# Kernel tuning notes

Measured on AMD Instinct MI355X. Metric: run time of the kernel, lower is better.

The kernel has to match this reference:

```python
"""Hybrid chunk-causal streaming-encoder trunk, DEPTH consecutive residual layers.

Inputs : x (BATCH, SEQ, D_MODEL) float32 plus all learned parameters (per-layer stacks).
Output : (BATCH, SEQ, D_MODEL), the residual stream after DEPTH layers, with the meta tokens dropped.

The 16 learned meta tokens are prepended, so the working length is L = N_META + SEQ.
Even layers: pre-RMSNorm -> ONE combined input projection whose columns are split between
  [RG-LRU recurrent branch | RG-LRU GeLU gate | FoX q | FoX k | FoX v | FoX forget logits].
  The head-group outputs are concatenated and passed through ONE output projection. Then pre-RMSNorm -> SwiGLU.
Odd layers : pre-RMSNorm -> multi-scale retention (chunkwise-recurrent form, chunk-causal), then pre-RMSNorm -> SwiGLU.
"""
import jax, jax.numpy as jnp
from jax import lax

D_MODEL = 4096
BATCH = 4
SEQ = 4096
DEPTH = 2

CHUNK = 64
N_META = 16
Q_BLOCK = 128
RMS_EPS = 1e-6

LRU_WIDTH = D_MODEL // 2
LRU_BLOCKS = 16
LRU_BLOCK_DIM = LRU_WIDTH // LRU_BLOCKS
CONV_WIDTH = 4
LRU_C = 8.0
FOX_HEADS = 16
FOX_HEAD_DIM = (D_MODEL // 2) // FOX_HEADS
FOX_WIDTH = FOX_HEADS * FOX_HEAD_DIM
AB_IN = 2 * LRU_WIDTH + 3 * FOX_WIDTH + FOX_HEADS
AB_MIX = LRU_WIDTH + FOX_WIDTH

RET_HEADS = 16
RET_QK_DIM = D_MODEL // RET_HEADS
RET_V_DIM = 2 * D_MODEL // RET_HEADS
RET_QK_WIDTH = RET_HEADS * RET_QK_DIM
RET_V_WIDTH = RET_HEADS * RET_V_DIM
RET_IN = 2 * RET_QK_WIDTH + 2 * RET_V_WIDTH
ROPE_BASE = 10000.0

D_FF = -(-8 * D_MODEL // (3 * 256)) * 256

N_EVEN = (DEPTH + 1) // 2
N_ODD = DEPTH // 2


def rms_norm(x, g):
    xf = x.astype(jnp.float32)
    y = xf * lax.rsqrt(jnp.mean(xf * xf, axis=-1, keepdims=True) + RMS_EPS)
    return (y * g.astype(jnp.float32)).astype(x.dtype)


def swiglu(x, w_gate, w_up, w_down):
    return (jax.nn.silu(x @ w_gate) * (x @ w_up)) @ w_down


def causal_depthwise_conv(x, w, b):
    L = x.shape[1]
    K = w.shape[0]
    xp = jnp.pad(x, ((0, 0), (K - 1, 0), (0, 0)))
    y = b
    for j in range(K):
        y = y + xp[:, j:j + L] * w[j]
    return y


def rg_lru(x, w_a, b_a, w_x, b_x, lam):
    Bsz, L, C = x.shape
    xb = x.reshape(Bsz, L, LRU_BLOCKS, LRU_BLOCK_DIM)
    r = jax.nn.sigmoid(jnp.einsum('blnc,ncd->blnd', xb, w_a).reshape(Bsz, L, C) + b_a)
    i = jax.nn.sigmoid(jnp.einsum('blnc,ncd->blnd', xb, w_x).reshape(Bsz, L, C) + b_x)
    log_a = -LRU_C * jax.nn.softplus(-lam.astype(jnp.float32)) * r.astype(jnp.float32)
    a = jnp.exp(log_a)
    gated_x = jnp.sqrt(-jnp.expm1(2.0 * log_a)) * (i * x).astype(jnp.float32)

    def combine(p, q):
        a1, b1 = p
        a2, b2 = q
        return a1 * a2, a2 * b1 + b2

    _, h = lax.associative_scan(combine, (a, gated_x), axis=1)
    return h.astype(x.dtype)


def forgetting_attention(q, k, v, f_logit):
    Bsz, L, H, Dh = q.shape
    log_f = jax.nn.log_sigmoid(f_logit.astype(jnp.float32))
    cum = jnp.cumsum(log_f, axis=1).transpose(0, 2, 1)
    n_blocks = -(-L // Q_BLOCK)
    pad = n_blocks * Q_BLOCK - L
    qp = jnp.pad(q, ((0, 0), (0, pad), (0, 0), (0, 0)))
    cq = jnp.pad(cum, ((0, 0), (0, 0), (0, pad)))
    scale = Dh ** -0.5
    key_pos = jnp.arange(L)

    def block(i):
        start = i * Q_BLOCK
        qb = lax.dynamic_slice_in_dim(qp, start, Q_BLOCK, axis=1)
        cb = lax.dynamic_slice_in_dim(cq, start, Q_BLOCK, axis=2)
        s = jnp.einsum('bqhd,bkhd->bhqk', qb, k).astype(jnp.float32) * scale
        s = s + cb[..., None] - cum[:, :, None, :]
        qpos = start + jnp.arange(Q_BLOCK)
        s = jnp.where(key_pos[None, :] <= qpos[:, None], s, -jnp.inf)
        p = jax.nn.softmax(s, axis=-1).astype(v.dtype)
        return jnp.einsum('bhqk,bkhd->bqhd', p, v)

    out = lax.map(block, jnp.arange(n_blocks))
    out = out.transpose(1, 0, 2, 3, 4).reshape(Bsz, n_blocks * Q_BLOCK, H, Dh)
    return out[:, :L]


def lru_fox_mixer(h, w_in, b_f, conv_w, conv_b, w_a, b_a, w_x, b_x, lam, q_norm, k_norm, w_out):
    Bsz, L, _ = h.shape
    z = h @ w_in
    cuts = [LRU_WIDTH, 2 * LRU_WIDTH, 2 * LRU_WIDTH + FOX_WIDTH,
            2 * LRU_WIDTH + 2 * FOX_WIDTH, 2 * LRU_WIDTH + 3 * FOX_WIDTH]
    x_lru, gate, q, k, v, f = jnp.split(z, cuts, axis=-1)
    x_lru = causal_depthwise_conv(x_lru, conv_w, conv_b)
    y_lru = rg_lru(x_lru, w_a, b_a, w_x, b_x, lam) * jax.nn.gelu(gate)
    q = rms_norm(q.reshape(Bsz, L, FOX_HEADS, FOX_HEAD_DIM), q_norm)
    k = rms_norm(k.reshape(Bsz, L, FOX_HEADS, FOX_HEAD_DIM), k_norm)
    v = v.reshape(Bsz, L, FOX_HEADS, FOX_HEAD_DIM)
    y_fox = forgetting_attention(q, k, v, f + b_f).reshape(Bsz, L, FOX_WIDTH)
    return jnp.concatenate([y_lru, y_fox.astype(y_lru.dtype)], axis=-1) @ w_out


def rotary(x, pos):
    half = x.shape[-1] // 2
    inv = ROPE_BASE ** (-jnp.arange(half, dtype=jnp.float32) / half)
    ang = pos[:, None].astype(jnp.float32) * inv[None, :]
    cos = jnp.cos(ang)[None, :, None, :]
    sin = jnp.sin(ang)[None, :, None, :]
    xf = x.astype(jnp.float32)
    x1, x2 = xf[..., :half], xf[..., half:]
    return jnp.concatenate([x1 * cos - x2 * sin, x1 * sin + x2 * cos], axis=-1).astype(x.dtype)


def retention_mixer(h, w_in, ret_norm, w_out):
    Bsz, L, _ = h.shape
    z = h @ w_in
    q, k, v, g = jnp.split(z, [RET_QK_WIDTH, 2 * RET_QK_WIDTH, 2 * RET_QK_WIDTH + RET_V_WIDTH], axis=-1)
    pos = jnp.arange(L)
    q = rotary(q.reshape(Bsz, L, RET_HEADS, RET_QK_DIM), pos)
    k = rotary(k.reshape(Bsz, L, RET_HEADS, RET_QK_DIM), pos) * (RET_QK_DIM ** -0.5)
    v = v.reshape(Bsz, L, RET_HEADS, RET_V_DIM)
    lead = (-N_META) % CHUNK
    padw = ((0, 0), (lead, 0), (0, 0), (0, 0))
    Lp = L + lead
    n_chunks = Lp // CHUNK

    def to_chunks(t):
        return jnp.pad(t, padw).reshape(Bsz, n_chunks, CHUNK, RET_HEADS, -1).transpose(1, 0, 3, 2, 4)

    qc, kc, vc = to_chunks(q), to_chunks(k), to_chunks(v)
    log_gamma = jnp.log(1.0 - 2.0 ** (-5.0 - jnp.arange(RET_HEADS, dtype=jnp.float32)))
    idx = jnp.arange(CHUNK, dtype=jnp.float32)
    intra_decay = jnp.exp(log_gamma[:, None, None] * jnp.abs(idx[:, None] - idx[None, :]))
    q_decay = jnp.exp(log_gamma[:, None] * (idx + 1.0))[..., None]
    k_decay = jnp.exp(log_gamma[:, None] * (CHUNK - 1.0 - idx))[..., None]
    chunk_decay = jnp.exp(log_gamma * CHUNK)[:, None, None]

    def step(S, inp):
        qb, kb, vb = inp
        s = jnp.einsum('bhcd,bhmd->bhcm', qb, kb) * intra_decay
        o = jnp.einsum('bhcm,bhme->bhce', s, vb) + jnp.einsum('bhcd,bhde->bhce', qb * q_decay, S)
        S = S * chunk_decay + jnp.einsum('bhmd,bhme->bhde', kb * k_decay, vb)
        return S, o

    S0 = jnp.zeros((Bsz, RET_HEADS, RET_QK_DIM, RET_V_DIM), jnp.float32)
    _, o = lax.scan(step, S0, (qc, kc, vc))
    o = o.transpose(1, 0, 3, 2, 4).reshape(Bsz, Lp, RET_HEADS, RET_V_DIM)[:, lead:]
    o = rms_norm(o, ret_norm.reshape(RET_HEADS, RET_V_DIM)).reshape(Bsz, L, RET_V_WIDTH).astype(h.dtype)
    return (jax.nn.silu(g) * o) @ w_out


def setup_inputs(seed: int = 0) -> dict:
    key = jax.random.key(seed)
    ks = jax.random.split(key, 24)
    f32 = jnp.float32

    def nrm(k, shape, fan_in):
        return jax.random.normal(k, shape, f32) * (fan_in ** -0.5)

    def gain(k, shape):
        return 1.0 + 0.01 * jax.random.normal(k, shape, f32)

    def small(k, shape):
        return 0.01 * jax.random.normal(k, shape, f32)

    a0 = jax.random.uniform(ks[11], (N_EVEN, LRU_WIDTH), f32, 0.9, 0.999)
    p = a0 ** (1.0 / LRU_C)
    lam = jnp.log(p) - jnp.log1p(-p)
    return {
        "x": jax.random.normal(ks[0], (BATCH, SEQ, D_MODEL), f32),
        "meta_tokens": jax.random.normal(ks[1], (N_META, D_MODEL), f32),
        "ab_norm": gain(ks[2], (N_EVEN, D_MODEL)),
        "ab_w_in": nrm(ks[3], (N_EVEN, D_MODEL, AB_IN), D_MODEL),
        "ab_b_f": 2.0 + 0.1 * jax.random.normal(ks[4], (N_EVEN, FOX_HEADS), f32),
        "ab_conv_w": nrm(ks[5], (N_EVEN, CONV_WIDTH, LRU_WIDTH), CONV_WIDTH),
        "ab_conv_b": small(ks[6], (N_EVEN, LRU_WIDTH)),
        "ab_w_a": nrm(ks[7], (N_EVEN, LRU_BLOCKS, LRU_BLOCK_DIM, LRU_BLOCK_DIM), LRU_BLOCK_DIM),
        "ab_b_a": small(ks[8], (N_EVEN, LRU_WIDTH)),
        "ab_w_x": nrm(ks[9], (N_EVEN, LRU_BLOCKS, LRU_BLOCK_DIM, LRU_BLOCK_DIM), LRU_BLOCK_DIM),
        "ab_b_x": small(ks[10], (N_EVEN, LRU_WIDTH)),
        "ab_lambda": lam,
        "ab_q_norm": gain(ks[12], (N_EVEN, FOX_HEAD_DIM)),
        "ab_k_norm": gain(ks[13], (N_EVEN, FOX_HEAD_DIM)),
        "ab_w_out": nrm(ks[14], (N_EVEN, AB_MIX, D_MODEL), AB_MIX),
        "c_norm": gain(ks[15], (N_ODD, D_MODEL)),
        "c_w_in": nrm(ks[16], (N_ODD, D_MODEL, RET_IN), D_MODEL),
        "c_ret_norm": gain(ks[17], (N_ODD, RET_V_WIDTH)),
        "c_w_out": nrm(ks[18], (N_ODD, RET_V_WIDTH, D_MODEL), RET_V_WIDTH),
        "ffn_norm": gain(ks[19], (DEPTH, D_MODEL)),
        "ffn_w_gate": nrm(ks[20], (DEPTH, D_MODEL, D_FF), D_MODEL),
        "ffn_w_up": nrm(ks[21], (DEPTH, D_MODEL, D_FF), D_MODEL),
        "ffn_w_down": nrm(ks[22], (DEPTH, D_FF, D_MODEL), D_FF),
    }


def reference(x, meta_tokens, ab_norm, ab_w_in, ab_b_f, ab_conv_w, ab_conv_b, ab_w_a, ab_b_a,
              ab_w_x, ab_b_x, ab_lambda, ab_q_norm, ab_k_norm, ab_w_out, c_norm, c_w_in,
              c_ret_norm, c_w_out, ffn_norm, ffn_w_gate, ffn_w_up, ffn_w_down):
    Bsz = x.shape[0]
    meta = jnp.broadcast_to(meta_tokens[None].astype(x.dtype), (Bsz, N_META, D_MODEL))
    h = jnp.concatenate([meta, x], axis=1)
    for layer in range(DEPTH):
        j = layer // 2
        if layer % 2 == 0:
            h = h + lru_fox_mixer(rms_norm(h, ab_norm[j]), ab_w_in[j], ab_b_f[j], ab_conv_w[j],
                                  ab_conv_b[j], ab_w_a[j], ab_b_a[j], ab_w_x[j], ab_b_x[j],
                                  ab_lambda[j], ab_q_norm[j], ab_k_norm[j], ab_w_out[j])
        else:
            h = h + retention_mixer(rms_norm(h, c_norm[j]), c_w_in[j], c_ret_norm[j], c_w_out[j])
        h = h + swiglu(rms_norm(h, ffn_norm[layer]), ffn_w_gate[layer], ffn_w_up[layer], ffn_w_down[layer])
    return h[:, N_META:]
```

## Files before the change

### kernel.hip

```cpp
#include <hip/hip_runtime.h>
#include <cstdio>
#include <cstdint>
#ifndef MK_PER_PHASE
#define MK_PER_PHASE 0
#endif
constexpr int DM = 4096, NB = 4, SEQ = 4096, NMETA = 16, LSEQ = NMETA + SEQ;
constexpr int MTOK = NB * SEQ;
constexpr int MMETA = MTOK;
constexpr int MP = 65 * 256;
constexpr int LRU_W = 2048, FOX_H = 16, FOX_D = 128, AB_IN = 10256, AB_Z = 10240;
constexpr int RET_H = 16, RET_QK = 256, RET_V = 512, RET_IN = 24576, RET_VW = 8192;
constexpr int DFF = 11008;
constexpr float RMS_EPS = 1e-6f;
namespace pg8 {
#define PG8_LAS __attribute__((address_space(3)))
typedef unsigned short bf16_t;
typedef short bf16x8 __attribute__((ext_vector_type(8)));
typedef float f32x4 __attribute__((ext_vector_type(4)));
typedef unsigned u32x4 __attribute__((ext_vector_type(4)));
constexpr int BM = 256, BK = 64, HALF = 128, HTB = HALF * BK * 2  , STAGE_BYTES = 8 * HTB, NXCD = 8, WGM = 8;

__host__ __device__ __forceinline__ int lds_byte(int r, int c) { const int st = (r >> 4) * 2 + (c >> 5), rr = r & 15, cc = c & 31, ob = rr * 64 + cc * 2; return st * 1024 + (ob ^ (((ob >> 9) & 1) << 5)); }
__host__ __device__ __forceinline__ void stage_rc(int b, int& R, int& C) { const int st = b / 1024, sb = b % 1024, swz = sb ^ (((sb >> 9) & 1) << 5); R = (st >> 1) * 16 + swz / 64; C = (st & 1) * 32 + (swz % 64) / 2; }
__host__ __device__ __forceinline__ int perm32(int rho) { const int n = rho >> 4, i = rho & 15; return 8 * (i >> 2) + 4 * n + (i & 3); }

struct Unit { int pm, pn, kb, kn; };
struct Gemm { const bf16_t* A; const bf16_t* Bt; int M, N, K; };

struct StaticOrder {
    int nM, nN, nwg, G, c, ntk;
    __host__ __device__ void init(int M, int N, int K, int G_, int c_) { nM = M / BM; nN = N / BM; nwg = nM * nN; G = G_; c = c_; ntk = K / BK; }
    __host__ __device__ bool next(int i, Unit& u) const {
        const long L = (long)i * G + c; if (L >= nwg) return false;
        int wgid = (int)L; { const int q = nwg / NXCD, r = nwg % NXCD, xcd = wgid % NXCD, off = wgid / NXCD; wgid = (xcd < r ? xcd * (q + 1) : r * (q + 1) + (xcd - r) * q) + off; }
        const int nig = WGM * nN, gid = wgid / nig, fm = gid * WGM, gsz = (nM - fm) < WGM ? (nM - fm) : WGM;
        u.pm = fm + ((wgid % nig) % gsz); u.pn = (wgid % nig) / gsz; u.kb = 0; u.kn = ntk; return true;
    }
    __device__ __forceinline__ void a_ready(const Unit&) const {}
    __device__ __forceinline__ void done(const Unit&) const {}
};

struct SplitMetaOrder : StaticOrder {
    int nreg, nsplit; unsigned* ticket; volatile PG8_LAS unsigned* flag;
    __device__ void init2(int N, int K, int G_, int c_, unsigned* ticket_, volatile PG8_LAS unsigned* flag_) { init(64 * BM, N, K, G_, c_); nreg = nwg; nsplit = 16; ticket = ticket_; flag = flag_; }
    __device__ bool next(int i, Unit& u) const {
        const long L = (long)i * G + c;
        if (L < nreg) return StaticOrder::next(i, u);
        const int x = (int)(L - nreg); if (x >= nsplit * nN) return false;
        const int s = x % nsplit; u.pm = 64; u.pn = x / nsplit;
        const int base = (ntk / 2) / nsplit, rem = (ntk / 2) % nsplit;
        u.kb = 2 * (s * base + (s < rem ? s : rem)); u.kn = 2 * (base + (s < rem ? 1 : 0)); return true;
    }
    __device__ __forceinline__ void a_ready(const Unit&) const {}
    __device__ __forceinline__ void done(const Unit& u) const {
        if (u.pm == 64) { asm volatile("s_waitcnt vmcnt(0)" ::: "memory");
            if ((threadIdx.x & 63) == 0) { const unsigned old = __hip_atomic_fetch_add(ticket, 1u, __ATOMIC_RELAXED, __HIP_MEMORY_SCOPE_AGENT); if (old + 1u == (unsigned)(nsplit * nN * 8)) flag[0] = 1u; } }
    }
};
__device__ __forceinline__ unsigned cvt_pk_bf16(float lo, float hi) { unsigned r; asm volatile("v_cvt_pk_bf16_f32 %0, %1, %2" : "=v"(r) : "v"(lo), "v"(hi)); return r; }
__device__ __forceinline__ u32x4 pack8(const f32x4 a, const f32x4 b) { u32x4 w; w.x = cvt_pk_bf16(a[0], a[1]); w.y = cvt_pk_bf16(a[2], a[3]); w.z = cvt_pk_bf16(b[0], b[1]); w.w = cvt_pk_bf16(b[2], b[3]); return w; }
__device__ __forceinline__ float row_rstd(const float* ssq, int r) { return 1.0f / sqrtf(ssq[r] * (1.0f / 4096.0f) + RMS_EPS); }

struct EpiIn0 {
    static constexpr bool PERM = true, AFTER_DRAIN = false;
    bf16_t* Z; float* F; const float* ssq;
    __device__ __forceinline__ void operator()(const f32x4 (&acc)[2][2][4][2], const Unit& u, int wr, int wc, int fr, int fq) const {
        const int row0 = u.pm * BM + wr * 64 + fr;
        if (u.pn < 40) {
            const int col0 = u.pn * BM + wc * 32 + 8 * fq;
#pragma unroll
            for (int ai = 0; ai < 2; ++ai)
#pragma unroll
                for (int m = 0; m < 4; ++m) { const int r = row0 + ai * HALF + m * 16; const float rs = row_rstd(ssq, r); bf16_t* rowp = Z + (size_t)r * AB_Z + col0;
#pragma unroll
                    for (int bj = 0; bj < 2; ++bj) *(u32x4*)(rowp + bj * HALF) = pack8(acc[ai][bj][m][0] * rs, acc[ai][bj][m][1] * rs); }
        } else if (wc == 0 && fq < 2) {
#pragma unroll
            for (int ai = 0; ai < 2; ++ai)
#pragma unroll
                for (int m = 0; m < 4; ++m) { const int r = row0 + ai * HALF + m * 16; const float rs = row_rstd(ssq, r); float* fp = F + (size_t)r * 16 + 8 * fq;
                    *(f32x4*)(fp) = acc[ai][0][m][0] * rs; *(f32x4*)(fp + 4) = acc[ai][0][m][1] * rs; }
        }
    }
};
struct EpiRes {
    static constexpr bool PERM = true, AFTER_DRAIN = false;
    float* Htok; float* Hmeta; bf16_t* XB; float* ssq_out; int K_TILES;
    __device__ __forceinline__ void operator()(const f32x4 (&acc)[2][2][4][2], const Unit& u, int wr, int wc, int fr, int fq) const {
        const int row0 = u.pm * BM + wr * 64 + fr, col0 = u.pn * BM + wc * 32 + 8 * fq;
        if (u.pm == MTOK / BM && u.kn != K_TILES) {
            if (wr == 0) {
#pragma unroll
                for (int m = 0; m < 4; ++m) { float* hp = Hmeta + (size_t)(m * 16 + fr) * DM + col0;
#pragma unroll
                    for (int bj = 0; bj < 2; ++bj)
#pragma unroll
                        for (int n = 0; n < 2; ++n)
#pragma unroll
                            for (int j = 0; j < 4; ++j) atomicAdd(hp + bj * HALF + 4 * n + j, acc[0][bj][m][n][j]); } }
            return; }
        float* H = u.pm < MTOK / BM ? Htok : Hmeta - (size_t)MTOK * DM;
#pragma unroll
        for (int ai = 0; ai < 2; ++ai)
#pragma unroll
            for (int m = 0; m < 4; ++m) { const int r = row0 + ai * HALF + m * 16; float* hp = H + (size_t)r * DM + col0; bf16_t* xp = XB + (size_t)r * DM + col0; float s = 0.f;
#pragma unroll
                for (int bj = 0; bj < 2; ++bj) { const f32x4 v0 = *(const f32x4*)(hp + bj * HALF) + acc[ai][bj][m][0], v1 = *(const f32x4*)(hp + bj * HALF + 4) + acc[ai][bj][m][1];
                    *(f32x4*)(hp + bj * HALF) = v0; *(f32x4*)(hp + bj * HALF + 4) = v1; *(u32x4*)(xp + bj * HALF) = pack8(v0, v1);
                    s += (v0[0] * v0[0] + v0[1] * v0[1]) + (v0[2] * v0[2] + v0[3] * v0[3]) + (v1[0] * v1[0] + v1[1] * v1[1]) + (v1[2] * v1[2] + v1[3] * v1[3]); }
                s += __shfl_xor(s, 16); s += __shfl_xor(s, 32);
                if (fq == 0) atomicAdd(ssq_out + r, s);
                asm volatile("" ::: "memory"); }
    }
};
struct EpiFinal {
    static constexpr bool PERM = true, AFTER_DRAIN = false;
    float* OUT;
    __device__ __forceinline__ void operator()(const f32x4 (&acc)[2][2][4][2], const Unit& u, int wr, int wc, int fr, int fq) const {
        const int row0 = u.pm * BM + wr * 64 + fr, col0 = u.pn * BM + wc * 32 + 8 * fq;
#pragma unroll
        for (int ai = 0; ai < 2; ++ai)
#pragma unroll
            for (int m = 0; m < 4; ++m) { const int r = row0 + ai * HALF + m * 16; float* op = OUT + (size_t)r * DM + col0; const float* hp = op;
#pragma unroll
                for (int bj = 0; bj < 2; ++bj) { const f32x4 v0 = *(const f32x4*)(hp + bj * HALF) + acc[ai][bj][m][0], v1 = *(const f32x4*)(hp + bj * HALF + 4) + acc[ai][bj][m][1];
                    *(f32x4*)(op + bj * HALF) = v0; *(f32x4*)(op + bj * HALF + 4) = v1; }
                asm volatile("" ::: "memory"); }
    }
};
struct EpiGU {
    static constexpr bool PERM = true, AFTER_DRAIN = false;
    bf16_t* HID; const float* ssq;
    __device__ __forceinline__ void operator()(const f32x4 (&acc)[2][2][4][2], const Unit& u, int wr, int wc, int fr, int fq) const {
        const int row0 = u.pm * BM + wr * 64 + fr, col0 = u.pn * HALF + wc * 32 + 8 * fq;
#pragma unroll
        for (int ai = 0; ai < 2; ++ai)
#pragma unroll
            for (int m = 0; m < 4; ++m) { const int r = row0 + ai * HALF + m * 16; const float rs = row_rstd(ssq, r); f32x4 o[2];
#pragma unroll
                for (int n = 0; n < 2; ++n)
#pragma unroll
                    for (int j = 0; j < 4; ++j) { const float g = acc[ai][0][m][n][j] * rs, uu = acc[ai][1][m][n][j] * rs;
                        o[n][j] = g * uu * __builtin_amdgcn_rcpf(1.0f + __expf(-g)); }
                *(u32x4*)(HID + (size_t)r * DFF + col0) = pack8(o[0], o[1]); }
    }
};
struct EpiIn1 {
    static constexpr bool PERM = true, AFTER_DRAIN = false;
    bf16_t* Z; const float* ssq;
    __device__ __forceinline__ void operator()(const f32x4 (&acc)[2][2][4][2], const Unit& u, int wr, int wc, int fr, int fq) const {
        const int row0 = u.pm * BM + wr * 64 + fr, col0 = u.pn * BM + wc * 32 + 8 * fq;
        if (u.pn < 32) {
            const float sc = u.pn < 16 ? 1.0f : 0.0625f;
            float inv[2][4];
#pragma unroll
            for (int n = 0; n < 2; ++n)
#pragma unroll
                for (int j = 0; j < 4; ++j) inv[n][j] = exp2f(-(float)(wc * 32 + 8 * fq + 4 * n + j) * (13.287712379549449f / 128.0f));
#pragma unroll
            for (int ai = 0; ai < 2; ++ai)
#pragma unroll
                for (int m = 0; m < 4; ++m) { const int r = row0 + ai * HALF + m * 16; const float rs = row_rstd(ssq, r) * sc;
                    const float t = (float)(r < MTOK ? NMETA + (r & (SEQ - 1)) : ((r - MTOK) & 15));
                    f32x4 o1[2], o2[2];
#pragma unroll
                    for (int n = 0; n < 2; ++n)
#pragma unroll
                        for (int j = 0; j < 4; ++j) { const float x1 = acc[ai][0][m][n][j] * rs, x2 = acc[ai][1][m][n][j] * rs;
                            const float ang = t * inv[n][j]; float rev = ang * 0.15915494309189535f; rev = rev - floorf(rev);
                            const float c = __builtin_amdgcn_cosf(rev), s = __builtin_amdgcn_sinf(rev);
                            o1[n][j] = x1 * c - x2 * s; o2[n][j] = x1 * s + x2 * c; }
                    bf16_t* rowp = Z + (size_t)r * RET_IN + col0;
                    *(u32x4*)(rowp) = pack8(o1[0], o1[1]); *(u32x4*)(rowp + HALF) = pack8(o2[0], o2[1]); }
        } else {
#pragma unroll
            for (int ai = 0; ai < 2; ++ai)
#pragma unroll
                for (int m = 0; m < 4; ++m) { const int r = row0 + ai * HALF + m * 16; const float rs = row_rstd(ssq, r); bf16_t* rowp = Z + (size_t)r * RET_IN + col0;
#pragma unroll
                    for (int bj = 0; bj < 2; ++bj) *(u32x4*)(rowp + bj * HALF) = pack8(acc[ai][bj][m][0] * rs, acc[ai][bj][m][1] * rs); }
        }
    }
};

template <class Epi, class Sched, bool ALIGN_EPI = false, bool SP2 = false>
__device__ __forceinline__ void gemm_phase(PG8_LAS unsigned char* lds, const Gemm g, const Sched& S, const Epi& E) {
    const int tid = threadIdx.x, wid = __builtin_amdgcn_readfirstlane(tid >> 6), lane = tid & 63, wr = wid >> 2, wc = wid & 3, fr = lane & 15, fq = lane >> 4;
    const int K = g.K; int nt;
    unsigned voffA[2], voffB[2];
#pragma unroll
    for (int i = 0; i < 2; ++i) { int R, C; stage_rc(tid * 16 + i * 8192, R, C); const int Rb = Epi::PERM ? ((R & ~31) + perm32(R & 31)) : R;
        voffA[i] = (unsigned)(R * K + C) * 2u; voffB[i] = (unsigned)(Rb * K + C) * 2u; }
    const size_t kstep = (size_t)(BK * 2);
    const size_t hstep = (size_t)HALF * K * 2;
    const size_t tstep = 2 * hstep;
    const unsigned ldsw = (unsigned)wid * 1024u;
    const int aoff = lds_byte(wr * 64 + fr, fq * 8), boff = lds_byte(wc * 32 + fr, fq * 8);
#define PG8_SA(b, h) (((b) * 2 + (h)) * HTB)
#define PG8_SB(b, h) ((4 + (b) * 2 + (h)) * HTB)
#define PG8_STAGE(bufoff, gbase, voff) do { _Pragma("unroll") for (int _i = 0; _i < 2; ++_i) \
        __builtin_amdgcn_global_load_lds((const unsigned*)((const char*)(gbase) + (voff)[_i]), (PG8_LAS unsigned*)(lds + (bufoff) + ldsw + _i * 8192), 16, 0, 0); } while (0)
#define PG8_LDA(dst, b, h) do { _Pragma("unroll") for (int m = 0; m < 4; ++m) _Pragma("unroll") for (int k = 0; k < 2; ++k) dst[m][k] = *(const PG8_LAS bf16x8*)(lds + PG8_SA(b, h) + aoff + m * 2048 + k * 1024); } while (0)
#define PG8_LDB(dst, b, h) do { _Pragma("unroll") for (int n = 0; n < 2; ++n) _Pragma("unroll") for (int k = 0; k < 2; ++k) dst[n][k] = *(const PG8_LAS bf16x8*)(lds + PG8_SB(b, h) + boff + n * 2048 + k * 1024); } while (0)
#define PG8_MMA(ai, bj, At, Bt) do { __builtin_amdgcn_s_setprio(1); _Pragma("unroll") for (int m = 0; m < 4; ++m) _Pragma("unroll") for (int n = 0; n < 2; ++n) _Pragma("unroll") for (int k = 0; k < 2; ++k) \
        acc[ai][bj][m][n] = __builtin_amdgcn_mfma_f32_16x16x32_bf16(Bt[n][k], At[m][k], acc[ai][bj][m][n], 0, 0, 0); __builtin_amdgcn_s_setprio(0); } while (0)
#define PG8_WAIT_V(n) asm volatile("s_waitcnt vmcnt(" #n ")" ::: "memory")
#define PG8_WAIT_L(n) asm volatile("s_waitcnt lgkmcnt(" #n ")" ::: "memory")
#define PG8_BAR __builtin_amdgcn_s_barrier()
#define PG8_SCHED __builtin_amdgcn_sched_barrier(0)
    Unit cur, nxt; int ui = 0;
    if (!S.next(0, cur)) return;
    nt = cur.kn;
    f32x4 acc[2][2][4][2];
#pragma unroll
    for (int a = 0; a < 2; ++a)
#pragma unroll
        for (int b = 0; b < 2; ++b)
#pragma unroll
            for (int m = 0; m < 4; ++m)
#pragma unroll
                for (int n = 0; n < 2; ++n) acc[a][b][m][n] = (f32x4){0.f, 0.f, 0.f, 0.f};
    bf16x8 At[4][2], B0[2][2], B1[2][2];
    const char* cA = (const char*)g.A + (size_t)cur.pm * tstep + (size_t)cur.kb * kstep; const char* cB = (const char*)g.Bt + (size_t)cur.pn * tstep + (size_t)cur.kb * kstep;
    S.a_ready(cur);
    if constexpr (SP2) {
        PG8_STAGE(PG8_SB(0, 0), cB, voffB); PG8_STAGE(PG8_SB(0, 1), cB + hstep, voffB); PG8_STAGE(PG8_SA(0, 0), cA, voffA); PG8_STAGE(PG8_SA(0, 1), cA + hstep, voffA);
        if (wr == 1) PG8_BAR;
        PG8_WAIT_V(2); PG8_BAR;
        PG8_STAGE(PG8_SB(1, 0), cB + kstep, voffB); PG8_STAGE(PG8_SA(1, 0), cA + kstep, voffA); PG8_STAGE(PG8_SB(1, 1), cB + hstep + kstep, voffB);
        PG8_WAIT_V(6); PG8_BAR;
    } else {
        PG8_STAGE(PG8_SB(0, 0), cB, voffB); PG8_STAGE(PG8_SA(0, 0), cA, voffA); PG8_STAGE(PG8_SB(0, 1), cB + hstep, voffB); PG8_STAGE(PG8_SA(0, 1), cA + hstep, voffA);
        if (wr == 1) PG8_BAR;
        PG8_WAIT_V(4); PG8_BAR;
        PG8_STAGE(PG8_SB(1, 0), cB + kstep, voffB); PG8_STAGE(PG8_SA(1, 0), cA + kstep, voffA); PG8_STAGE(PG8_SB(1, 1), cB + hstep + kstep, voffB);
        PG8_WAIT_V(6); PG8_BAR;
    }
    for (;;) {
        const bool has_next = S.next(ui + 1, nxt);
        const char* nA = has_next ? (const char*)g.A + (size_t)nxt.pm * tstep + (size_t)nxt.kb * kstep : cA; const char* nB = has_next ? (const char*)g.Bt + (size_t)nxt.pn * tstep + (size_t)nxt.kb * kstep : cB;
        for (int t = 0; t < nt; t += 2) {
            const bool last = (t == nt - 2);
            const char* a1 = cA + (size_t)(t + 1) * kstep;
            const char* a2 = last ? nA : cA + (size_t)(t + 2) * kstep; const char* b2 = last ? nB : cB + (size_t)(t + 2) * kstep;
            const char* a3 = a2 + kstep; const char* b3 = b2 + kstep;
            if (last && has_next) S.a_ready(nxt);
            if constexpr (SP2) {
            PG8_LDB(B0, 0, 0); PG8_LDB(B1, 0, 1); PG8_SCHED; PG8_LDA(At, 0, 0); PG8_STAGE(PG8_SA(1, 1), a1 + hstep, voffA);
            PG8_WAIT_V(8); PG8_WAIT_L(0); PG8_BAR; PG8_MMA(0, 0, At, B0); PG8_MMA(0, 1, At, B1); PG8_BAR; PG8_SCHED;
            PG8_LDA(At, 0, 1); PG8_STAGE(PG8_SB(0, 0), b2, voffB); PG8_STAGE(PG8_SB(0, 1), b2 + hstep, voffB); PG8_STAGE(PG8_SA(0, 0), a2, voffA);
            PG8_WAIT_V(8); PG8_WAIT_L(0); PG8_BAR; PG8_MMA(1, 0, At, B0); PG8_MMA(1, 1, At, B1); PG8_BAR; PG8_SCHED;
            PG8_LDB(B0, 1, 0); PG8_LDB(B1, 1, 1); PG8_SCHED; PG8_LDA(At, 1, 0); PG8_STAGE(PG8_SA(0, 1), a2 + hstep, voffA);
            PG8_WAIT_V(8); PG8_WAIT_L(0); PG8_BAR; PG8_MMA(0, 0, At, B0); PG8_MMA(0, 1, At, B1); PG8_BAR; PG8_SCHED;
            PG8_LDA(At, 1, 1); PG8_STAGE(PG8_SB(1, 0), b3, voffB); PG8_STAGE(PG8_SB(1, 1), b3 + hstep, voffB); PG8_STAGE(PG8_SA(1, 0), a3, voffA);
            PG8_WAIT_V(8); PG8_WAIT_L(0); PG8_BAR; PG8_MMA(1, 0, At, B0); PG8_MMA(1, 1, At, B1); PG8_BAR; PG8_SCHED;
            } else {
            PG8_LDB(B0, 0, 0); PG8_SCHED; PG8_LDA(At, 0, 0); PG8_STAGE(PG8_SA(1, 1), a1 + hstep, voffA);
            PG8_WAIT_L(8); PG8_BAR; PG8_WAIT_L(0); PG8_MMA(0, 0, At, B0); PG8_BAR; PG8_SCHED;
            PG8_LDB(B1, 0, 1); PG8_STAGE(PG8_SB(0, 0), b2, voffB);
            PG8_BAR; PG8_WAIT_L(0); PG8_MMA(0, 1, At, B1); PG8_BAR;
            PG8_LDA(At, 0, 1); PG8_STAGE(PG8_SA(0, 0), a2, voffA);
            PG8_BAR; PG8_WAIT_L(0); PG8_MMA(1, 0, At, B0); PG8_BAR; PG8_SCHED;
            PG8_STAGE(PG8_SB(0, 1), b2 + hstep, voffB);
            PG8_WAIT_V(6); PG8_BAR; PG8_MMA(1, 1, At, B1); PG8_BAR;
            PG8_LDB(B0, 1, 0); PG8_SCHED; PG8_LDA(At, 1, 0); PG8_STAGE(PG8_SA(0, 1), a2 + hstep, voffA);
            PG8_WAIT_L(8); PG8_BAR; PG8_WAIT_L(0); PG8_MMA(0, 0, At, B0); PG8_BAR; PG8_SCHED;
            PG8_LDB(B1, 1, 1); PG8_STAGE(PG8_SB(1, 0), b3, voffB);
            PG8_BAR; PG8_WAIT_L(0); PG8_MMA(0, 1, At, B1); PG8_BAR;
            PG8_LDA(At, 1, 1); PG8_STAGE(PG8_SA(1, 0), a3, voffA);
            PG8_BAR; PG8_WAIT_L(0); PG8_MMA(1, 0, At, B0); PG8_BAR; PG8_SCHED;
            PG8_STAGE(PG8_SB(1, 1), b3 + hstep, voffB);
            PG8_WAIT_V(6); PG8_BAR; PG8_MMA(1, 1, At, B1); PG8_BAR;
            }
        }
        if constexpr (ALIGN_EPI) { if (wr == 0) PG8_BAR; }
        if constexpr (!Epi::AFTER_DRAIN) { E(acc, cur, wr, wc, fr, fq); S.done(cur); }
        if (!has_next) break;
#pragma unroll
        for (int a = 0; a < 2; ++a)
#pragma unroll
            for (int b = 0; b < 2; ++b)
#pragma unroll
                for (int m = 0; m < 4; ++m)
#pragma unroll
                    for (int n = 0; n < 2; ++n) acc[a][b][m][n] = (f32x4){0.f, 0.f, 0.f, 0.f};
        cur = nxt; cA = nA; cB = nB; ++ui; nt = cur.kn;
        if constexpr (ALIGN_EPI) { if (wr == 1) PG8_BAR; }
    }
    PG8_WAIT_V(0);
    if constexpr (!ALIGN_EPI) { if (wr == 0) PG8_BAR; }
    PG8_BAR;
    if constexpr (Epi::AFTER_DRAIN) { E.fused(acc, cur, wr, wc, fr, fq, lds, wid, lane); S.done(cur); }
#undef PG8_SA
#undef PG8_SB
#undef PG8_STAGE
#undef PG8_LDA
#undef PG8_LDB
#undef PG8_MMA
#undef PG8_WAIT_V
#undef PG8_WAIT_L
#undef PG8_BAR
#undef PG8_SCHED
}
}

constexpr size_t MiB = 1u << 20;
constexpr size_t WS_CTL = 0, CTL_ZERO_BYTES = 2 * MiB;
constexpr size_t WS_SSQ1 = 64 * 1024, WS_SSQ2 = 192 * 1024, WS_SSQ3 = 320 * 1024, WS_SSQO = 512 * 1024;
constexpr size_t WS_SSQ0 = 2 * MiB;
constexpr size_t WS_FBUF = 2 * MiB + 512 * 1024;
constexpr size_t WS_HMETA = 4 * MiB;
constexpr size_t WS_WIN0 = 8 * MiB, WS_WOUT0 = 90 * MiB, WS_WGU0 = 122 * MiB, WS_WD0 = 294 * MiB, WS_WIN1 = 380 * MiB, WS_WOUT1 = 572 * MiB, WS_WGU1 = 636 * MiB, WS_WD1 = 808 * MiB;
constexpr size_t WS_WAT = 894 * MiB, WS_WXT = WS_WAT + 512 * 1024;
constexpr size_t WS_XB = 896 * MiB, WS_Z = 1026 * MiB, WS_END = 1806 * MiB;
constexpr size_t WS_Y0 = WS_Z + 400 * MiB;
constexpr size_t WS_Y1 = 8 * MiB;
static_assert(WS_SSQO + (size_t)MP * 16 * 4 <= CTL_ZERO_BYTES && WS_FBUF + (size_t)MP * 16 * 4 <= WS_HMETA && WS_HMETA + (size_t)256 * DM * 4 <= WS_WIN0, "ctl map");
static_assert(WS_WIN0 + (size_t)41 * 256 * DM * 2 <= WS_WOUT0 && WS_WGU0 + (size_t)2 * DFF * DM * 2 <= WS_WD0 && WS_WD0 + (size_t)DM * DFF * 2 <= WS_WIN1 && WS_WIN1 + (size_t)RET_IN * DM * 2 <= WS_WOUT1, "weight map");
static_assert(WS_WOUT1 + (size_t)DM * RET_VW * 2 <= WS_WGU1 && WS_WGU1 + (size_t)2 * DFF * DM * 2 <= WS_WD1 && WS_WD1 + (size_t)DM * DFF * 2 <= WS_WAT, "weight map 2");
static_assert(WS_XB + (size_t)MP * DM * 2 <= WS_Z && WS_Z + (size_t)MP * RET_IN * 2 <= WS_END && WS_Z + (size_t)MP * AB_Z * 2 <= WS_Y0 && WS_Z + (size_t)MP * DFF * 2 <= WS_Y0 && WS_Y0 + (size_t)MP * DM * 2 <= WS_END && WS_Y1 + (size_t)MP * RET_VW * 2 <= WS_WD0, "activation map");
constexpr int CW_TMO = 0, CW_Q2 = 64, CW_TK3 = 256, CW_TK5 = 320, CW_BAR = 4096;
constexpr int RING_BYTES = 131072;
constexpr int LDS_BYTES = 147456;
constexpr int MISC_OFF = LDS_BYTES - 256;
constexpr int NWAVES = 8, NTHREADS = 512;
constexpr int NPHASES = 12;

#define GAS __attribute__((address_space(1)))
#define LAS __attribute__((address_space(3)))
typedef unsigned short bf16;
typedef unsigned v4u __attribute__((ext_vector_type(4)));
typedef unsigned v2u __attribute__((ext_vector_type(2)));
typedef float f32x4 __attribute__((ext_vector_type(4)));
typedef short bf16x8 __attribute__((ext_vector_type(8)));
typedef short bf16x4 __attribute__((ext_vector_type(4)));
typedef GAS unsigned gu32;
#define RLX_AGENT __ATOMIC_RELAXED, __HIP_MEMORY_SCOPE_AGENT
#define LDS_WAIT() asm volatile("s_waitcnt lgkmcnt(0)" ::: "memory")
#define VM_WAIT() asm volatile("s_waitcnt vmcnt(0)" ::: "memory")
__device__ __forceinline__ unsigned f2bf(float f) { unsigned u = __builtin_bit_cast(unsigned, f); return (u + 0x7fffu + ((u >> 16) & 1u)) >> 16; }
__device__ __forceinline__ unsigned pk2(float lo, float hi) { return pg8::cvt_pk_bf16(lo, hi); }
__device__ __forceinline__ float bflo(unsigned w) { return __builtin_bit_cast(float, w << 16); }
__device__ __forceinline__ float bfhi(unsigned w) { return __builtin_bit_cast(float, w & 0xffff0000u); }
__device__ __forceinline__ float bf2f(unsigned short h) { return __builtin_bit_cast(float, (unsigned)h << 16); }
__device__ __forceinline__ void unpack8(const v4u w, float (&f)[8]) { f[0] = bflo(w.x); f[1] = bfhi(w.x); f[2] = bflo(w.y); f[3] = bfhi(w.y); f[4] = bflo(w.z); f[5] = bfhi(w.z); f[6] = bflo(w.w); f[7] = bfhi(w.w); }
__device__ __forceinline__ v4u pack8f(const float (&f)[8]) { v4u w; w.x = pk2(f[0], f[1]); w.y = pk2(f[2], f[3]); w.z = pk2(f[4], f[5]); w.w = pk2(f[6], f[7]); return w; }
__device__ __forceinline__ int row_of(int b, int t) { return t < NMETA ? MMETA + NMETA * b + t : b * SEQ + (t - NMETA); }
__device__ __forceinline__ f32x4 mfma16(bf16x8 a, bf16x8 b, f32x4 c) { return __builtin_amdgcn_mfma_f32_16x16x32_bf16(a, b, c, 0, 0, 0); }

#define XB_TMO      128
#define XB_XCNT(j)  (256  + 64 * (j))
#define XB_XSUB(j)  (1280 + 64 * (j))
#define XB_XGEN(j)  (2304 + 64 * (j))
#define XB_TOP      3328
#define XB_TOPGEN   3392
#define XCD_BAR_WORDS 3456
#define XB_SPIN_CAP (1u << 22)

__device__ __forceinline__ unsigned xb_ld(unsigned* p)              { return __hip_atomic_load(p, __ATOMIC_RELAXED, __HIP_MEMORY_SCOPE_AGENT); }
__device__ __forceinline__ unsigned xb_add(unsigned* p, unsigned v) { return __hip_atomic_fetch_add(p, v, __ATOMIC_RELAXED, __HIP_MEMORY_SCOPE_AGENT); }
__device__ __forceinline__ unsigned xb_xcc_id() { return (unsigned)__builtin_amdgcn_s_getreg((3 << 11) | 20) & 0xFu; }
#define XB_SPIN(cond, bar) do { unsigned _sp = 0; while (cond) { __builtin_amdgcn_s_sleep(1); \
    if ((++_sp & 255u) == 0u) { if (xb_ld(&(bar)[XB_TMO])) break; if (_sp > XB_SPIN_CAP) { atomicAdd(&(bar)[XB_TMO], 1u); break; } } } } while (0)

struct XcdBarrier {
    unsigned* bar; unsigned x;
    volatile LAS unsigned* st;
};
__device__ __forceinline__ XcdBarrier xcd_barrier_post(unsigned* bar, volatile LAS unsigned* st) {
    XcdBarrier b; b.bar = bar; b.x = xb_xcc_id(); b.st = st;
    if (threadIdx.x == 0) (void)xb_add(&bar[XB_XCNT(b.x)], 1u);
    return b;
}
__device__ __forceinline__ void xcd_barrier_complete(unsigned* bar, unsigned x, unsigned& nloc, unsigned& nx) {
    const unsigned G = gridDim.x * gridDim.y * gridDim.z;
    unsigned sum, cnt, mine, sp = 0u;
    for (;;) {
        sum = 0u; cnt = 0u; mine = 0u;
#pragma unroll
        for (unsigned j = 0; j < 16; ++j) { const unsigned c = xb_ld(&bar[XB_XCNT(j)]); sum += c; cnt += (c > 0u) ? 1u : 0u; mine = (j == x) ? c : mine; }
        if (sum == G) break;
        __builtin_amdgcn_s_sleep(1);
        if ((++sp & 255u) == 0u) { if (xb_ld(&bar[XB_TMO])) break; if (sp > XB_SPIN_CAP) { atomicAdd(&bar[XB_TMO], 1u); break; } }
    }
    nloc = mine > 0u ? mine : 1u; nx = cnt > 0u ? cnt : 1u;
}
__device__ __forceinline__ void xcd_barrier(const XcdBarrier& b) {
    asm volatile("s_waitcnt vmcnt(0)" ::: "memory");
    __syncthreads();
    if (threadIdx.x == 0) {
        unsigned* bar = b.bar;
        __builtin_amdgcn_s_waitcnt(0);
        unsigned nloc = b.st[0], nx = b.st[1];
        if (nloc == 0u) { xcd_barrier_complete(bar, b.x, nloc, nx); b.st[0] = nloc; b.st[1] = nx; }
        const unsigned old = xb_add(&bar[XB_XSUB(b.x)], 1u);
        const unsigned gen = old / nloc;
        if (old + 1u == (gen + 1u) * nloc) {
            __builtin_amdgcn_fence(__ATOMIC_RELEASE, "agent");
            asm volatile("s_waitcnt vmcnt(0)" ::: "memory");
            const unsigned og = xb_add(&bar[XB_TOP], 1u);
            const unsigned tg = og / nx;
            if (og + 1u == (tg + 1u) * nx) xb_add(&bar[XB_TOPGEN], 1u);
            else XB_SPIN(xb_ld(&bar[XB_TOPGEN]) == tg, bar);
            __builtin_amdgcn_fence(__ATOMIC_ACQUIRE, "agent");
            xb_add(&bar[XB_XGEN(b.x)], 1u);
            asm volatile("s_waitcnt vmcnt(0)" ::: "memory");
        } else {
            XB_SPIN(xb_ld(&bar[XB_XGEN(b.x)]) == gen, bar);
            __builtin_amdgcn_fence(__ATOMIC_ACQUIRE, "agent");
            asm volatile("s_waitcnt vmcnt(0)" ::: "memory");
        }
    }
    __syncthreads();
}

struct Args { const float* in[23]; float* out; unsigned char* ws; int ph_lo, ph_hi; };
__device__ __forceinline__ float* h_row(float* out, unsigned char* ws, int r) { return r < MTOK ? out + (size_t)r * DM : (float*)(ws + WS_HMETA) + (size_t)(r - MTOK) * DM; }
struct Frame {
    LAS unsigned char* lds;
    volatile LAS unsigned* MISC;
    unsigned char* ws;
    int tid, lane, wave, G;
};
__device__ __forceinline__ float wave_sum(float v) {
#pragma unroll
    for (int o = 1; o < 64; o <<= 1) v += __shfl_xor(v, o);
    return v;
}

template <int MODE, int KCH>
__device__ __forceinline__ void p0_tr(const float* W, int K, int N, const float* gain, bf16* WT, LAS unsigned* tile, int item, int lane) {
    const int nnb = (N + 63) / 64, kc = item / nnb, nb = item - kc * nnb, k0 = kc * KCH, n0 = nb * 64;
    const int kq = lane >> 4, nq = lane & 15; const int n = n0 + 4 * nq; const bool ok = n < N;
    const float* src = W + (size_t)(k0 + 2 * kq) * N + (ok ? n : 0);
    const int nr = lane >> 3, kch = lane & 7;
#pragma unroll 1
    for (int sub = 0; sub < KCH / 64; ++sub) {
        const int kb = k0 + 64 * sub;
#pragma unroll
        for (int half = 0; half < 2; ++half) {
            f32x4 v[4][2];
#pragma unroll
            for (int i = 0; i < 4; ++i) { const float* p = src + (size_t)(64 * sub + 32 * half + 8 * i) * N; v[i][0] = *(const GAS f32x4*)p; v[i][1] = *(const GAS f32x4*)(p + N); }
#pragma unroll
            for (int i = 0; i < 4; ++i) { float g0 = 1.f, g1 = 1.f; if (gain) { g0 = gain[kb + 32 * half + 8 * i + 2 * kq]; g1 = gain[kb + 32 * half + 8 * i + 2 * kq + 1]; }
#pragma unroll
                for (int c = 0; c < 4; ++c) tile[(4 * nq + c) * 33 + 16 * half + 4 * i + kq] = pk2(v[i][0][c] * g0, v[i][1][c] * g1); }
        }
        LDS_WAIT(); asm volatile("" ::: "memory");
#pragma unroll
        for (int st = 0; st < 8; ++st) { const int row = 8 * st + nr; const LAS unsigned* tp = tile + row * 33 + 4 * kch;
            v4u o; o.x = tp[0]; o.y = tp[1]; o.z = tp[2]; o.w = tp[3];
            const int ng = n0 + row; const int drow = MODE == 0 ? ng : (MODE == 1 ? 256 * (ng >> 7) + (ng & 127) : 256 * (ng >> 7) + 128 + (ng & 127));
            if (ng < N) *(GAS v4u*)(WT + (size_t)drow * K + kb + 8 * kch) = o; }
        LDS_WAIT(); asm volatile("" ::: "memory");
    }
}
__device__ __forceinline__ void p0_row(Frame& F, const float* x, const float* meta, float* out, int r) {
    float* hrow = h_row(out, F.ws, r); bf16* xrow = (bf16*)(F.ws + WS_XB) + (size_t)r * DM;
    const float* src = r < MTOK ? x + (size_t)r * DM : meta + (size_t)((r - MTOK) & 15) * DM;
    const bool pad = r >= MTOK + NB * NMETA;
    float s = 0.f;
#pragma unroll 4
    for (int j = 0; j < 16; ++j) { const int e = (F.lane + 64 * j) * 4;
        f32x4 v = pad ? (f32x4){0.f, 0.f, 0.f, 0.f} : *(const GAS f32x4*)(src + e);
        s += (v.x * v.x + v.y * v.y) + (v.z * v.z + v.w * v.w);
        *(GAS f32x4*)(hrow + e) = v; v2u w; w.x = pk2(v.x, v.y); w.y = pk2(v.z, v.w); *(GAS v2u*)(xrow + e) = w; }
    s = wave_sum(s);
    if (F.lane == 0) ((float*)(F.ws + WS_SSQ0))[r] = s;
}
constexpr int P0_KC = 256;
constexpr int CV_G = 172 * (DM / P0_KC), CV_D = 64 * (DFF / P0_KC), CV_IN1 = 384 * (DM / P0_KC), CV_O1 = 64 * (RET_VW / P0_KC);
constexpr int CV_FINE = 2 * (2 * CV_G + CV_D) + CV_IN1 + CV_O1;
constexpr int CV_PER = 32, N_CONV = (CV_FINE + CV_PER - 1) / CV_PER;
struct ConvPtrs { const float *wg, *wu, *wd, *win1, *wo1, *fnorm, *cnorm; };
__device__ __forceinline__ void conv_fine_b2(unsigned char* ws, LAS unsigned* tile, const ConvPtrs P, int it, int lane) {
    int r = it;
    if (r < CV_G) { p0_tr<1, P0_KC>(P.wg, DM, DFF, P.fnorm, (bf16*)(ws + WS_WGU0), tile, r, lane); return; } r -= CV_G;
    if (r < CV_G) { p0_tr<2, P0_KC>(P.wu, DM, DFF, P.fnorm, (bf16*)(ws + WS_WGU0), tile, r, lane); return; } r -= CV_G;
    if (r < CV_D) { p0_tr<0, P0_KC>(P.wd, DFF, DM, nullptr, (bf16*)(ws + WS_WD0), tile, r, lane); return; } r -= CV_D;
    if (r < CV_IN1) { p0_tr<0, P0_KC>(P.win1, DM, RET_IN, P.cnorm, (bf16*)(ws + WS_WIN1), tile, r, lane); return; } r -= CV_IN1;
    if (r < CV_O1) { p0_tr<0, P0_KC>(P.wo1, RET_VW, DM, nullptr, (bf16*)(ws + WS_WOUT1), tile, r, lane); return; } r -= CV_O1;
    if (r < CV_G) { p0_tr<1, P0_KC>(P.wg + (size_t)DM * DFF, DM, DFF, P.fnorm + DM, (bf16*)(ws + WS_WGU1), tile, r, lane); return; } r -= CV_G;
    if (r < CV_G) { p0_tr<2, P0_KC>(P.wu + (size_t)DM * DFF, DM, DFF, P.fnorm + DM, (bf16*)(ws + WS_WGU1), tile, r, lane); return; } r -= CV_G;
    p0_tr<0, P0_KC>(P.wd + (size_t)DFF * DM, DFF, DM, nullptr, (bf16*)(ws + WS_WD1), tile, r, lane);
}
__device__ __forceinline__ void conv_item(unsigned char* ws, LAS unsigned char* ldsb, ConvPtrs P, int ci, int wave, int lane) {
    LAS unsigned* tile = (LAS unsigned*)(ldsb + wave * 8448);
    for (int k = wave; k < CV_PER; k += NWAVES) { const int it = __builtin_amdgcn_readfirstlane(ci * CV_PER + k); if (it < CV_FINE) conv_fine_b2(ws, tile, P, it, lane); }
}
__device__ __forceinline__ void p0_prologue(Frame& F, const Args& A) {
    const int gw = __builtin_amdgcn_readfirstlane(blockIdx.x * NWAVES + F.wave), NGW = F.G * NWAVES;
    unsigned char* ws = F.ws;
    constexpr int KC = P0_KC; LAS unsigned* tile = (LAS unsigned*)(F.lds + F.wave * 8448);
    constexpr int I_IN0 = 161 * (DM / KC), I_SQ = 64 * (DM / KC), I_BD = 16 * 2;
    constexpr int NITEMS = I_IN0 + I_SQ + 2 * I_BD;
    for (int it = gw; it < NITEMS; it += NGW) {
        int r = it;
        if (r < I_IN0) { p0_tr<0, KC>(A.in[3], DM, AB_IN, A.in[2], (bf16*)(ws + WS_WIN0), tile, r, F.lane); continue; } r -= I_IN0;
        if (r < I_SQ) { p0_tr<0, KC>(A.in[14], DM, DM, nullptr, (bf16*)(ws + WS_WOUT0), tile, r, F.lane); continue; } r -= I_SQ;
        if (r < I_BD) { const int blk = r >> 1; p0_tr<0, 128>(A.in[7] + (size_t)blk * 16384, 128, 128, nullptr, (bf16*)(ws + WS_WAT) + (size_t)blk * 16384, tile, r & 1, F.lane); continue; } r -= I_BD;
        { const int blk = r >> 1; p0_tr<0, 128>(A.in[9] + (size_t)blk * 16384, 128, 128, nullptr, (bf16*)(ws + WS_WXT) + (size_t)blk * 16384, tile, r & 1, F.lane); }
    }
    for (int m = gw; m < MP; m += NGW) p0_row(F, A.in[0], A.in[1], A.out, m);
}

__device__ __forceinline__ float sigmoidf_fast(float x) { return __builtin_amdgcn_rcpf(1.0f + __expf(-x)); }
__device__ __forceinline__ float gelu_tanh(float g) { const float z = 0.7978845608028654f * (g + 0.044715f * g * g * g); const float e = __expf(2.0f * z); return 0.5f * g * (2.0f - 2.0f * __builtin_amdgcn_rcpf(e + 1.0f)); }

constexpr int LRU_XA = 0, LRU_XA_STRIDE = 272, LRU_XF = 17408, LRU_XF_STRIDE = 132  , LRU_SA = 51200, LRU_SB = 83968, LRU_CARRY = 116736;
__device__ __forceinline__ void lru_item(Frame& F, const Args& A, int b, int n) {
    const bf16* z0 = (const bf16*)(F.ws + WS_Z); bf16* y0 = (bf16*)(F.ws + WS_Y0);
    const int tid = F.tid, lane = F.lane, w = F.wave, fr = lane & 15, fq = lane >> 4;
    LAS unsigned char* lds = F.lds;
    LAS float* XF = (LAS float*)(lds + LRU_XF); LAS float* SA = (LAS float*)(lds + LRU_SA); LAS float* SB = (LAS float*)(lds + LRU_SB); LAS float* CARRY = (LAS float*)(lds + LRU_CARRY);
    const int c8 = (tid & 15) * 8, r4 = tid >> 4;
    const int ch0 = n * 128 + c8;
    float cw[4][8], cb[8];
#pragma unroll
    for (int e = 0; e < 8; ++e) { cb[e] = A.in[6][ch0 + e];
#pragma unroll
        for (int j = 0; j < 4; ++j) cw[j][e] = A.in[5][j * LRU_W + ch0 + e]; }
    const int dch = n * 128 + 16 * w + fr;
    const float ba = A.in[8][dch], bx = A.in[10][dch];
    const float cneg = -8.0f * log1pf(expf(-A.in[11][dch]));
    bf16x8 bwa[4], bwx[4];
    { const bf16* wat = (const bf16*)(F.ws + WS_WAT) + ((size_t)n * 128 + 16 * w + fr) * 128 + 8 * fq; const bf16* wxt = (const bf16*)(F.ws + WS_WXT) + ((size_t)n * 128 + 16 * w + fr) * 128 + 8 * fq;
#pragma unroll
      for (int ks = 0; ks < 4; ++ks) { bwa[ks] = *(const bf16x8*)(wat + 32 * ks); bwx[ks] = *(const bf16x8*)(wxt + 32 * ks); } }
    if (tid < 128) CARRY[tid] = 0.f;
    for (int tau = 0; tau < 65; ++tau) {
        v4u gv[2];
#pragma unroll
        for (int q = 0; q < 2; ++q) {
            const int rr = r4 + 32 * q, t = 64 * tau + rr - 48;
            float xc[8];
#pragma unroll
            for (int e = 0; e < 8; ++e) xc[e] = cb[e];
            gv[q] = (v4u){0u, 0u, 0u, 0u};
            if (t >= 0) {
                gv[q] = *(const GAS v4u*)(z0 + (size_t)row_of(b, t) * AB_Z + LRU_W + ch0);
#pragma unroll
                for (int j = 0; j < 4; ++j) { const int tj = t - 3 + j;
                    if (tj >= 0) { const v4u xv = *(const GAS v4u*)(z0 + (size_t)row_of(b, tj) * AB_Z + ch0); float xf[8]; unpack8(xv, xf);
#pragma unroll
                        for (int e = 0; e < 8; ++e) xc[e] += cw[j][e] * xf[e]; } }
            }
            *(LAS v4u*)(lds + LRU_XA + rr * LRU_XA_STRIDE + c8 * 2) = pack8f(xc);
            *(LAS f32x4*)(XF + rr * LRU_XF_STRIDE + c8) = (f32x4){xc[0], xc[1], xc[2], xc[3]};
            *(LAS f32x4*)(XF + rr * LRU_XF_STRIDE + c8 + 4) = (f32x4){xc[4], xc[5], xc[6], xc[7]};
        }
        __syncthreads();
        f32x4 accr[4], acci[4];
#pragma unroll
        for (int m = 0; m < 4; ++m) { accr[m] = (f32x4){0.f, 0.f, 0.f, 0.f}; acci[m] = (f32x4){0.f, 0.f, 0.f, 0.f}; }
#pragma unroll
        for (int m = 0; m < 4; ++m)
#pragma unroll
            for (int ks = 0; ks < 4; ++ks) { const bf16x8 a = *(const LAS bf16x8*)(lds + LRU_XA + (16 * m + fr) * LRU_XA_STRIDE + (32 * ks + 8 * fq) * 2);
                accr[m] = mfma16(a, bwa[ks], accr[m]); acci[m] = mfma16(a, bwx[ks], acci[m]); }
#pragma unroll
        for (int m = 0; m < 4; ++m)
#pragma unroll
            for (int g = 0; g < 4; ++g) { const int rr = 16 * m + 4 * fq + g, d = 16 * w + fr;
                const float rg = sigmoidf_fast(accr[m][g] + ba), ig = sigmoidf_fast(acci[m][g] + bx);
                const float la = cneg * rg; const float av = __expf(la); const float mult = sqrtf(fmaxf(1.0f - __expf(2.0f * la), 0.f));
                float bv = mult * (ig * XF[rr * LRU_XF_STRIDE + d]);
                if (tau == 0 && rr < 48) bv = 0.f;
                SA[rr * 128 + d] = av; SB[rr * 128 + d] = bv; }
        __syncthreads();
        if (tid < 128) { float h = CARRY[tid];
#pragma unroll 8
            for (int rr = 0; rr < 64; ++rr) { h = SA[rr * 128 + tid] * h + SB[rr * 128 + tid]; SB[rr * 128 + tid] = h; }
            CARRY[tid] = h; }
        __syncthreads();
#pragma unroll
        for (int q = 0; q < 2; ++q) {
            const int rr = r4 + 32 * q, t = 64 * tau + rr - 48;
            if (t >= 0) { float gf[8], o[8]; unpack8(gv[q], gf);
                const f32x4 h0 = *(const LAS f32x4*)(SB + rr * 128 + c8), h1 = *(const LAS f32x4*)(SB + rr * 128 + c8 + 4);
#pragma unroll
                for (int e = 0; e < 4; ++e) { o[e] = h0[e] * gelu_tanh(gf[e]); o[e + 4] = h1[e] * gelu_tanh(gf[e + 4]); }
                *(GAS v4u*)(y0 + (size_t)row_of(b, t) * DM + ch0) = pack8f(o); }
        }
    }
    __syncthreads();
}

constexpr int AT_KT = 0, AT_STRIDE = 272, AT_VN = 17408, AT_CUM = 34816, AT_SCAN = 52224;
__device__ __forceinline__ float log_sigmoid(float x) { return fminf(x, 0.f) - log1pf(__expf(-fabsf(x))); }
__device__ __forceinline__ void attn_item(Frame& F, const Args& A, int b, int h, int j) {
    const bf16* z0 = (const bf16*)(F.ws + WS_Z); bf16* y0 = (bf16*)(F.ws + WS_Y0); const float* fbuf = (const float*)(F.ws + WS_FBUF);
    const int tid = F.tid, lane = F.lane, w = F.wave, fr = lane & 15, fq = lane >> 4;
    LAS unsigned char* lds = F.lds;
    LAS float* CUM = (LAS float*)(lds + AT_CUM); LAS float* SCAN = (LAS float*)(lds + AT_SCAN);
    constexpr float LOG2E = 1.4426950408889634f;
    const int nT = NMETA + 256 * j;
    { const float bf_h = A.in[4][h];
      float loc[9]; float run = 0.f;
#pragma unroll
      for (int e = 0; e < 9; ++e) { const int t = 9 * tid + e; float v = 0.f; if (t < nT) v = log_sigmoid(fbuf[(size_t)row_of(b, t) * 16 + h] + bf_h); run += v; loc[e] = run; }
      float inc = run;
#pragma unroll
      for (int o = 1; o < 64; o <<= 1) { const float t = __shfl_up(inc, o); if (lane >= o) inc += t; }
      if (lane == 63) SCAN[w] = inc;
      __syncthreads();
      float off = inc - run;
      for (int k = 0; k < w; ++k) off += SCAN[k];
#pragma unroll
      for (int e = 0; e < 9; ++e) { const int t = 9 * tid + e; if (t < nT) CUM[t + 240] = (off + loc[e]) * LOG2E; }
      if (tid < 240) CUM[tid] = 0.f;
      __syncthreads(); }
    bf16x8 qf[2][4]; float bq[2];
    const int ubase = 256 * j + 32 * w;
#pragma unroll
    for (int m = 0; m < 2; ++m) {
        const int u = ubase + 16 * m + fr; const int t = u - 240; const int r = row_of(b, t < 0 ? 0 : t);
        const bf16* qp = z0 + (size_t)r * AB_Z + 4096 + 128 * h + 8 * fq;
        float qv[4][8]; float s = 0.f;
#pragma unroll
        for (int ks = 0; ks < 4; ++ks) { const v4u raw = *(const GAS v4u*)(qp + 32 * ks); unpack8(raw, qv[ks]);
#pragma unroll
            for (int e = 0; e < 8; ++e) s += qv[ks][e] * qv[ks][e]; }
        s += __shfl_xor(s, 16); s += __shfl_xor(s, 32);
        const float rs = (1.0f / sqrtf(s * (1.0f / 128.0f) + RMS_EPS)) * (0.08838834764831845f * LOG2E);
#pragma unroll
        for (int ks = 0; ks < 4; ++ks) { float o[8];
#pragma unroll
            for (int e = 0; e < 8; ++e) o[e] = qv[ks][e] * rs * A.in[12][32 * ks + 8 * fq + e];
            const v4u pk = pack8f(o); qf[m][ks] = __builtin_bit_cast(bf16x8, pk); }
        bq[m] = CUM[u];
    }
    f32x4 O[2][8]; float mrow[2], lrow[2];
#pragma unroll
    for (int m = 0; m < 2; ++m) {
#pragma unroll
        for (int dt = 0; dt < 8; ++dt) O[m][dt] = (f32x4){0.f, 0.f, 0.f, 0.f};
        mrow[m] = -1e30f; lrow[m] = 0.f; }
    const int imax = 4 * j + 3;
    const int skey = tid >> 3, sdc = (tid & 7) * 16;
    const unsigned vbase = (unsigned)(size_t)lds + AT_VN + (4u * fq + ((unsigned)(lane & 15) >> 2)) * AT_STRIDE + 8u * (unsigned)(lane & 3);
    v4u kreg[2], vreg[2];
    { const int t = 64 * 3 + skey - 240; const int r = row_of(b, t < 0 ? 0 : t); const bf16* kp = z0 + (size_t)r * AB_Z + 6144 + 128 * h + sdc; const bf16* vp = z0 + (size_t)r * AB_Z + 8192 + 128 * h + sdc;
      kreg[0] = *(const GAS v4u*)(kp); kreg[1] = *(const GAS v4u*)(kp + 8); vreg[0] = *(const GAS v4u*)(vp); vreg[1] = *(const GAS v4u*)(vp + 8); }
    for (int i = 3; i <= imax; ++i) {
        __syncthreads();
        { float kv[16]; { float a8[8], b8[8]; unpack8(kreg[0], a8); unpack8(kreg[1], b8);
#pragma unroll
            for (int e = 0; e < 8; ++e) { kv[e] = a8[e]; kv[8 + e] = b8[e]; } }
          float s = 0.f;
#pragma unroll
          for (int e = 0; e < 16; ++e) s += kv[e] * kv[e];
          s += __shfl_xor(s, 1); s += __shfl_xor(s, 2); s += __shfl_xor(s, 4);
          const float rs = 1.0f / sqrtf(s * (1.0f / 128.0f) + RMS_EPS);
          float o0[8], o1[8];
          { const f32x4 g0 = *(const GAS f32x4*)(A.in[13] + sdc), g1 = *(const GAS f32x4*)(A.in[13] + sdc + 4), g2 = *(const GAS f32x4*)(A.in[13] + sdc + 8), g3 = *(const GAS f32x4*)(A.in[13] + sdc + 12);
#pragma unroll
          for (int e = 0; e < 4; ++e) { o0[e] = kv[e] * rs * g0[e]; o0[4 + e] = kv[4 + e] * rs * g1[e]; o1[e] = kv[8 + e] * rs * g2[e]; o1[4 + e] = kv[12 + e] * rs * g3[e]; } }
          *(LAS v4u*)(lds + AT_KT + skey * AT_STRIDE + sdc * 2) = pack8f(o0);
          *(LAS v4u*)(lds + AT_KT + skey * AT_STRIDE + sdc * 2 + 16) = pack8f(o1);
          *(LAS v4u*)(lds + AT_VN + skey * AT_STRIDE + sdc * 2) = vreg[0];
          *(LAS v4u*)(lds + AT_VN + skey * AT_STRIDE + sdc * 2 + 16) = vreg[1]; }
        __syncthreads();
        if (i < imax) { const int t = 64 * (i + 1) + skey - 240; const int r = row_of(b, t); const bf16* kp = z0 + (size_t)r * AB_Z + 6144 + 128 * h + sdc; const bf16* vp = z0 + (size_t)r * AB_Z + 8192 + 128 * h + sdc;
            kreg[0] = *(const GAS v4u*)(kp); kreg[1] = *(const GAS v4u*)(kp + 8); vreg[0] = *(const GAS v4u*)(vp); vreg[1] = *(const GAS v4u*)(vp + 8); }
        if (64 * i <= ubase + 31) {
            f32x4 S[2][4];
#pragma unroll
            for (int m = 0; m < 2; ++m)
#pragma unroll
                for (int nt = 0; nt < 4; ++nt) S[m][nt] = (f32x4){0.f, 0.f, 0.f, 0.f};
#pragma unroll
            for (int nt = 0; nt < 4; ++nt)
#pragma unroll
                for (int ks = 0; ks < 4; ++ks) { const bf16x8 kf = *(const LAS bf16x8*)(lds + AT_KT + (16 * nt + fr) * AT_STRIDE + (32 * ks + 8 * fq) * 2);
                    S[0][nt] = mfma16(kf, qf[0][ks], S[0][nt]); S[1][nt] = mfma16(kf, qf[1][ks], S[1][nt]); }
            f32x4 bk[4];
#pragma unroll
            for (int nt = 0; nt < 4; ++nt) bk[nt] = *(const LAS f32x4*)(CUM + 64 * i + 16 * nt + 4 * fq);
            const bool need_mask = (i == 3) || (64 * i + 63 > ubase);
            bf16x8 pb[2][2];
#pragma unroll
            for (int m = 0; m < 2; ++m) {
                const int uq = ubase + 16 * m + fr;
                float mx = -__builtin_inff();
#pragma unroll
                for (int nt = 0; nt < 4; ++nt)
#pragma unroll
                    for (int g = 0; g < 4; ++g) { float sv = S[m][nt][g] + (bq[m] - bk[nt][g]);
                        if (need_mask) { const int uk = 64 * i + 16 * nt + 4 * fq + g; if (uk > uq || uk < 240) sv = -__builtin_inff(); }
                        S[m][nt][g] = sv; mx = fmaxf(mx, sv); }
                mx = fmaxf(mx, __shfl_xor(mx, 16)); mx = fmaxf(mx, __shfl_xor(mx, 32));
                const float mn = fmaxf(mrow[m], mx);
                const float alpha = __builtin_amdgcn_exp2f(mrow[m] - mn); mrow[m] = mn;
                float ps = 0.f;
#pragma unroll
                for (int nt = 0; nt < 4; ++nt)
#pragma unroll
                    for (int g = 0; g < 4; ++g) { const float p = __builtin_amdgcn_exp2f(S[m][nt][g] - mn); ps += p; S[m][nt][g] = p; }
                lrow[m] = lrow[m] * alpha + ps;
#pragma unroll
                for (int dt = 0; dt < 8; ++dt) O[m][dt] *= alpha;
#pragma unroll
                for (int k2 = 0; k2 < 2; ++k2) { v4u pw; pw.x = pk2(S[m][2 * k2][0], S[m][2 * k2][1]); pw.y = pk2(S[m][2 * k2][2], S[m][2 * k2][3]); pw.z = pk2(S[m][2 * k2 + 1][0], S[m][2 * k2 + 1][1]); pw.w = pk2(S[m][2 * k2 + 1][2], S[m][2 * k2 + 1][3]);
                    pb[m][k2] = __builtin_bit_cast(bf16x8, pw); }
            }
            { v2u vp[16]; asm volatile("ds_read_b64_tr_b16 %0, %16 offset:0 \n\tds_read_b64_tr_b16 %1, %16 offset:4352 \n\tds_read_b64_tr_b16 %2, %16 offset:8704 \n\tds_read_b64_tr_b16 %3, %16 offset:13056 \n\tds_read_b64_tr_b16 %4, %16 offset:32 \n\tds_read_b64_tr_b16 %5, %16 offset:4384 \n\tds_read_b64_tr_b16 %6, %16 offset:8736 \n\tds_read_b64_tr_b16 %7, %16 offset:13088 \n\tds_read_b64_tr_b16 %8, %16 offset:64 \n\tds_read_b64_tr_b16 %9, %16 offset:4416 \n\tds_read_b64_tr_b16 %10, %16 offset:8768 \n\tds_read_b64_tr_b16 %11, %16 offset:13120 \n\tds_read_b64_tr_b16 %12, %16 offset:96 \n\tds_read_b64_tr_b16 %13, %16 offset:4448 \n\tds_read_b64_tr_b16 %14, %16 offset:8800 \n\tds_read_b64_tr_b16 %15, %16 offset:13152 \n\ts_waitcnt lgkmcnt(0)" : "=&v"(vp[0]), "=&v"(vp[1]), "=&v"(vp[2]), "=&v"(vp[3]), "=&v"(vp[4]), "=&v"(vp[5]), "=&v"(vp[6]), "=&v"(vp[7]), "=&v"(vp[8]), "=&v"(vp[9]), "=&v"(vp[10]), "=&v"(vp[11]), "=&v"(vp[12]), "=&v"(vp[13]), "=&v"(vp[14]), "=&v"(vp[15]) : "v"(vbase) : "memory");
              { v4u aw; aw.x = vp[0].x; aw.y = vp[0].y; aw.z = vp[1].x; aw.w = vp[1].y; const bf16x8 vfr = __builtin_bit_cast(bf16x8, aw); O[0][0] = mfma16(vfr, pb[0][0], O[0][0]); O[1][0] = mfma16(vfr, pb[1][0], O[1][0]); }
              { v4u aw; aw.x = vp[2].x; aw.y = vp[2].y; aw.z = vp[3].x; aw.w = vp[3].y; const bf16x8 vfr = __builtin_bit_cast(bf16x8, aw); O[0][0] = mfma16(vfr, pb[0][1], O[0][0]); O[1][0] = mfma16(vfr, pb[1][1], O[1][0]); }
              { v4u aw; aw.x = vp[4].x; aw.y = vp[4].y; aw.z = vp[5].x; aw.w = vp[5].y; const bf16x8 vfr = __builtin_bit_cast(bf16x8, aw); O[0][1] = mfma16(vfr, pb[0][0], O[0][1]); O[1][1] = mfma16(vfr, pb[1][0], O[1][1]); }
              { v4u aw; aw.x = vp[6].x; aw.y = vp[6].y; aw.z = vp[7].x; aw.w = vp[7].y; const bf16x8 vfr = __builtin_bit_cast(bf16x8, aw); O[0][1] = mfma16(vfr, pb[0][1], O[0][1]); O[1][1] = mfma16(vfr, pb[1][1], O[1][1]); }
              { v4u aw; aw.x = vp[8].x; aw.y = vp[8].y; aw.z = vp[9].x; aw.w = vp[9].y; const bf16x8 vfr = __builtin_bit_cast(bf16x8, aw); O[0][2] = mfma16(vfr, pb[0][0], O[0][2]); O[1][2] = mfma16(vfr, pb[1][0], O[1][2]); }
              { v4u aw; aw.x = vp[10].x; aw.y = vp[10].y; aw.z = vp[11].x; aw.w = vp[11].y; const bf16x8 vfr = __builtin_bit_cast(bf16x8, aw); O[0][2] = mfma16(vfr, pb[0][1], O[0][2]); O[1][2] = mfma16(vfr, pb[1][1], O[1][2]); }
              { v4u aw; aw.x = vp[12].x; aw.y = vp[12].y; aw.z = vp[13].x; aw.w = vp[13].y; const bf16x8 vfr = __builtin_bit_cast(bf16x8, aw); O[0][3] = mfma16(vfr, pb[0][0], O[0][3]); O[1][3] = mfma16(vfr, pb[1][0], O[1][3]); }
              { v4u aw; aw.x = vp[14].x; aw.y = vp[14].y; aw.z = vp[15].x; aw.w = vp[15].y; const bf16x8 vfr = __builtin_bit_cast(bf16x8, aw); O[0][3] = mfma16(vfr, pb[0][1], O[0][3]); O[1][3] = mfma16(vfr, pb[1][1], O[1][3]); }
            }
            { v2u vp[16]; asm volatile("ds_read_b64_tr_b16 %0, %16 offset:128 \n\tds_read_b64_tr_b16 %1, %16 offset:4480 \n\tds_read_b64_tr_b16 %2, %16 offset:8832 \n\tds_read_b64_tr_b16 %3, %16 offset:13184 \n\tds_read_b64_tr_b16 %4, %16 offset:160 \n\tds_read_b64_tr_b16 %5, %16 offset:4512 \n\tds_read_b64_tr_b16 %6, %16 offset:8864 \n\tds_read_b64_tr_b16 %7, %16 offset:13216 \n\tds_read_b64_tr_b16 %8, %16 offset:192 \n\tds_read_b64_tr_b16 %9, %16 offset:4544 \n\tds_read_b64_tr_b16 %10, %16 offset:8896 \n\tds_read_b64_tr_b16 %11, %16 offset:13248 \n\tds_read_b64_tr_b16 %12, %16 offset:224 \n\tds_read_b64_tr_b16 %13, %16 offset:4576 \n\tds_read_b64_tr_b16 %14, %16 offset:8928 \n\tds_read_b64_tr_b16 %15, %16 offset:13280 \n\ts_waitcnt lgkmcnt(0)" : "=&v"(vp[0]), "=&v"(vp[1]), "=&v"(vp[2]), "=&v"(vp[3]), "=&v"(vp[4]), "=&v"(vp[5]), "=&v"(vp[6]), "=&v"(vp[7]), "=&v"(vp[8]), "=&v"(vp[9]), "=&v"(vp[10]), "=&v"(vp[11]), "=&v"(vp[12]), "=&v"(vp[13]), "=&v"(vp[14]), "=&v"(vp[15]) : "v"(vbase) : "memory");
              { v4u aw; aw.x = vp[0].x; aw.y = vp[0].y; aw.z = vp[1].x; aw.w = vp[1].y; const bf16x8 vfr = __builtin_bit_cast(bf16x8, aw); O[0][4] = mfma16(vfr, pb[0][0], O[0][4]); O[1][4] = mfma16(vfr, pb[1][0], O[1][4]); }
              { v4u aw; aw.x = vp[2].x; aw.y = vp[2].y; aw.z = vp[3].x; aw.w = vp[3].y; const bf16x8 vfr = __builtin_bit_cast(bf16x8, aw); O[0][4] = mfma16(vfr, pb[0][1], O[0][4]); O[1][4] = mfma16(vfr, pb[1][1], O[1][4]); }
              { v4u aw; aw.x = vp[4].x; aw.y = vp[4].y; aw.z = vp[5].x; aw.w = vp[5].y; const bf16x8 vfr = __builtin_bit_cast(bf16x8, aw); O[0][5] = mfma16(vfr, pb[0][0], O[0][5]); O[1][5] = mfma16(vfr, pb[1][0], O[1][5]); }
              { v4u aw; aw.x = vp[6].x; aw.y = vp[6].y; aw.z = vp[7].x; aw.w = vp[7].y; const bf16x8 vfr = __builtin_bit_cast(bf16x8, aw); O[0][5] = mfma16(vfr, pb[0][1], O[0][5]); O[1][5] = mfma16(vfr, pb[1][1], O[1][5]); }
              { v4u aw; aw.x = vp[8].x; aw.y = vp[8].y; aw.z = vp[9].x; aw.w = vp[9].y; const bf16x8 vfr = __builtin_bit_cast(bf16x8, aw); O[0][6] = mfma16(vfr, pb[0][0], O[0][6]); O[1][6] = mfma16(vfr, pb[1][0], O[1][6]); }
              { v4u aw; aw.x = vp[10].x; aw.y = vp[10].y; aw.z = vp[11].x; aw.w = vp[11].y; const bf16x8 vfr = __builtin_bit_cast(bf16x8, aw); O[0][6] = mfma16(vfr, pb[0][1], O[0][6]); O[1][6] = mfma16(vfr, pb[1][1], O[1][6]); }
              { v4u aw; aw.x = vp[12].x; aw.y = vp[12].y; aw.z = vp[13].x; aw.w = vp[13].y; const bf16x8 vfr = __builtin_bit_cast(bf16x8, aw); O[0][7] = mfma16(vfr, pb[0][0], O[0][7]); O[1][7] = mfma16(vfr, pb[1][0], O[1][7]); }
              { v4u aw; aw.x = vp[14].x; aw.y = vp[14].y; aw.z = vp[15].x; aw.w = vp[15].y; const bf16x8 vfr = __builtin_bit_cast(bf16x8, aw); O[0][7] = mfma16(vfr, pb[0][1], O[0][7]); O[1][7] = mfma16(vfr, pb[1][1], O[1][7]); }
            }
        }
    }
#pragma unroll
    for (int m = 0; m < 2; ++m) {
        float l = lrow[m]; l += __shfl_xor(l, 16); l += __shfl_xor(l, 32);
        const int t = ubase + 16 * m + fr - 240;
        if (t >= 0) { const float il = 1.0f / l; bf16* op = y0 + (size_t)row_of(b, t) * DM + LRU_W + 128 * h + 4 * fq;
#pragma unroll
            for (int dt = 0; dt < 8; ++dt) { v2u o; o.x = pk2(O[m][dt][0] * il, O[m][dt][1] * il); o.y = pk2(O[m][dt][2] * il, O[m][dt][3] * il); *(GAS v2u*)(op + 16 * dt) = o; } }
    }
    __syncthreads();
}

__device__ __forceinline__ int p2_fetch(Frame& F, gu32* qctr) {
    if (F.tid == 0) F.MISC[0] = __hip_atomic_fetch_add(qctr, 1u, RLX_AGENT);
    __syncthreads();
    const int item = (int)F.MISC[0];
    __syncthreads();
    return item;
}
__device__ __forceinline__ void p2_mixer0(Frame& F, const Args& A, int rep) {
    gu32* qctr = (gu32*)(F.ws + WS_CTL) + CW_Q2 + 64 * rep;
    constexpr int N_LRU = NB * 16, N_ATT = NB * FOX_H * 17;
    constexpr int RB = (N_ATT / 3) < (N_CONV / 2) ? (N_ATT / 3) : (N_CONV / 2), REM_ATT = N_ATT - 3 * RB, REM_CONV = N_CONV - 2 * RB;
    int item = p2_fetch(F, qctr);
    while (item < N_LRU) { lru_item(F, A, item >> 4, item & 15); item = p2_fetch(F, qctr); }
    while (item < N_LRU + N_ATT + N_CONV) {
        const int y = item - N_LRU; int att = -1, cv = -1;
        if (y < 5 * RB) { const int blk = y / 5, sl = y - 5 * blk; if (sl == 1 || sl == 3) cv = 2 * blk + (sl >> 1); else att = 3 * blk + (sl >> 1); }
        else { const int y2 = y - 5 * RB; if (y2 < REM_ATT) att = 3 * RB + y2; else cv = 2 * RB + (y2 - REM_ATT); }
        if (rep != 0) cv = -2;
        Frame G = F; { int tz = F.tid; asm volatile("" : "+v"(tz)); G.tid = tz; G.lane = tz & 63; G.wave = __builtin_amdgcn_readfirstlane(tz >> 6); }
        if (att >= 0) { const int j = 16 - att / 64, bh = att % 64; attn_item(G, A, bh >> 4, bh & 15, j); }
        else if (cv >= 0) { const ConvPtrs CP{A.in[20], A.in[21], A.in[22], A.in[16], A.in[18], A.in[19], A.in[15]}; conv_item(G.ws, G.lds, CP, cv, G.wave, G.lane); }
        item = p2_fetch(F, qctr);
    }
}

constexpr int RT_SQ = 528, RT_SV = 272, RT_SS_STRIDE = 144;
constexpr int RT_QS = 0, RT_KN = 33792, RT_VN = 67584, RT_VS = 84992, RT_SS = 102400;
static_assert(RT_KN == 64 * RT_SQ && RT_VN == RT_KN + 64 * RT_SQ && RT_VS == RT_VN + 64 * RT_SV && RT_SS == RT_VS + 64 * RT_SV && RT_SS + 64 * RT_SS_STRIDE <= MISC_OFF, "retention LDS map");
__device__ __forceinline__ int ret_row(int b, int c, int idx) { return c == 0 ? (idx < 48 ? -1 : MMETA + NMETA * b + (idx - 48)) : b * SEQ + 64 * (c - 1) + idx; }
__device__ __forceinline__ void ret_item(Frame& F, const Args& A, int b, int h, int es, bool accum) {
    const bf16* z1 = (const bf16*)(F.ws + WS_Z); bf16* ob = (bf16*)(F.ws + WS_Y1); float* ssqo = (float*)(F.ws + WS_SSQO);
    const int tid = F.tid, lane = F.lane, w = F.wave, fr = lane & 15, fq = lane >> 4;
    LAS unsigned char* lds = F.lds;
    const float lg = log1pf(-exp2f(-5.0f - (float)h)) * 1.4426950408889634f;
    const float cdec = __builtin_amdgcn_exp2f(lg * 64.0f);
    f32x4 Sacc[16];
#pragma unroll
    for (int dt = 0; dt < 16; ++dt) Sacc[dt] = (f32x4){0.f, 0.f, 0.f, 0.f};
    const int qrow = tid >> 5, qd = (tid & 31) * 8;
    const int vrow = tid >> 4, ve = (tid & 15) * 8;
    const float kd0 = __builtin_amdgcn_exp2f(lg * (float)(63 - vrow)), kd1 = __builtin_amdgcn_exp2f(lg * (float)(31 - vrow));
    const unsigned lbase = (unsigned)(size_t)lds;
    const unsigned trq = (unsigned)((lane & 15) >> 2), trp = (unsigned)(lane & 3);
    const unsigned kbase = lbase + RT_KN + (8u * fq + trq) * RT_SQ + 8u * trp;
    const unsigned vbase = lbase + RT_VN + (8u * fq + trq) * RT_SV + 32u * w + 8u * trp;
    const unsigned vsbase = vbase + (RT_VS - RT_VN);
    v4u qreg[4], kreg[4], vreg[2];
    const size_t qcol = (size_t)h * RET_QK + qd, kcol = 4096 + (size_t)h * RET_QK + qd, vcol = 8192 + (size_t)h * RET_V + 128 * es + ve;
#define RT_PREFETCH(c) do { \
        _Pragma("unroll") for (int k = 0; k < 4; ++k) { const int r = ret_row(b, (c), qrow + 16 * k); \
            if (r >= 0) { qreg[k] = *(const GAS v4u*)(z1 + (size_t)r * RET_IN + qcol); kreg[k] = *(const GAS v4u*)(z1 + (size_t)r * RET_IN + kcol); } \
            else { qreg[k] = (v4u){0u, 0u, 0u, 0u}; kreg[k] = (v4u){0u, 0u, 0u, 0u}; } } \
        _Pragma("unroll") for (int k = 0; k < 2; ++k) { const int r = ret_row(b, (c), vrow + 32 * k); \
            if (r >= 0) vreg[k] = *(const GAS v4u*)(z1 + (size_t)r * RET_IN + vcol); else vreg[k] = (v4u){0u, 0u, 0u, 0u}; } } while (0)
    RT_PREFETCH(0);
    for (int c = 0; c < 65; ++c) {
        __syncthreads();
#pragma unroll
        for (int k = 0; k < 4; ++k) { const int m = qrow + 16 * k;
            *(LAS v4u*)(lds + RT_QS + m * RT_SQ + qd * 2) = qreg[k];
            *(LAS v4u*)(lds + RT_KN + m * RT_SQ + qd * 2) = kreg[k]; }
#pragma unroll
        for (int k = 0; k < 2; ++k) { const int m = vrow + 32 * k; float vf8[8]; unpack8(vreg[k], vf8); const float kd = k == 0 ? kd0 : kd1;
            *(LAS v4u*)(lds + RT_VN + m * RT_SV + ve * 2) = vreg[k];
#pragma unroll
            for (int e = 0; e < 8; ++e) vf8[e] *= kd;
            *(LAS v4u*)(lds + RT_VS + m * RT_SV + ve * 2) = pack8f(vf8); }
        __syncthreads();
        if (c < 64) RT_PREFETCH(c + 1);
        { const int it = w >> 1, mt0 = 2 * (w & 1);
          f32x4 sacc[2] = {(f32x4){0.f, 0.f, 0.f, 0.f}, (f32x4){0.f, 0.f, 0.f, 0.f}};
#pragma unroll
          for (int ks = 0; ks < 8; ++ks) { const bf16x8 a = *(const LAS bf16x8*)(lds + RT_QS + (16 * it + fr) * RT_SQ + (32 * ks + 8 * fq) * 2);
#pragma unroll
              for (int q = 0; q < 2; ++q) { const bf16x8 kb = *(const LAS bf16x8*)(lds + RT_KN + (16 * (mt0 + q) + fr) * RT_SQ + (32 * ks + 8 * fq) * 2); sacc[q] = mfma16(a, kb, sacc[q]); } }
#pragma unroll
          for (int q = 0; q < 2; ++q)
#pragma unroll
              for (int g = 0; g < 4; ++g) { const int i = 16 * it + 4 * fq + g, m = 16 * (mt0 + q) + fr; const int dd = i > m ? i - m : m - i;
                  const float sv = sacc[q][g] * __builtin_amdgcn_exp2f(lg * (float)dd);
                  *(LAS unsigned short*)(lds + RT_SS + i * RT_SS_STRIDE + m * 2) = (unsigned short)(pk2(sv, 0.f) & 0xffffu); } }
        __syncthreads();
        f32x4 acc[4];
#pragma unroll
        for (int mi = 0; mi < 4; ++mi) acc[mi] = (f32x4){0.f, 0.f, 0.f, 0.f};
#pragma unroll
        for (int kk = 0; kk < 8; ++kk) {
            v4u bw; bw.x = pk2(Sacc[2 * kk][0], Sacc[2 * kk][1]); bw.y = pk2(Sacc[2 * kk][2], Sacc[2 * kk][3]); bw.z = pk2(Sacc[2 * kk + 1][0], Sacc[2 * kk + 1][1]); bw.w = pk2(Sacc[2 * kk + 1][2], Sacc[2 * kk + 1][3]);
            const bf16x8 bfrag = __builtin_bit_cast(bf16x8, bw);
#pragma unroll
            for (int mi = 0; mi < 4; ++mi) { const LAS unsigned char* qp = lds + RT_QS + (16 * mi + fr) * RT_SQ + (32 * kk + 4 * fq) * 2;
                const v2u lo = *(const LAS v2u*)(qp), hi = *(const LAS v2u*)(qp + 32);
                v4u aw; aw.x = lo.x; aw.y = lo.y; aw.z = hi.x; aw.w = hi.y;
                acc[mi] = mfma16(__builtin_bit_cast(bf16x8, aw), bfrag, acc[mi]); } }
#pragma unroll
        for (int mi = 0; mi < 4; ++mi)
#pragma unroll
            for (int g = 0; g < 4; ++g) acc[mi][g] *= __builtin_amdgcn_exp2f(lg * (float)(16 * mi + 4 * fq + g + 1));
        v2u vp[8];
        asm volatile("ds_read_b64_tr_b16 %0, %4 offset:0 \n\tds_read_b64_tr_b16 %1, %4 offset:1088 \n\tds_read_b64_tr_b16 %2, %4 offset:8704 \n\tds_read_b64_tr_b16 %3, %4 offset:9792 \n\ts_waitcnt lgkmcnt(0)" : "=&v"(vp[0]), "=&v"(vp[1]), "=&v"(vp[2]), "=&v"(vp[3]) : "v"(vbase) : "memory");
        asm volatile("ds_read_b64_tr_b16 %0, %4 offset:0 \n\tds_read_b64_tr_b16 %1, %4 offset:1088 \n\tds_read_b64_tr_b16 %2, %4 offset:8704 \n\tds_read_b64_tr_b16 %3, %4 offset:9792 \n\ts_waitcnt lgkmcnt(0)" : "=&v"(vp[4]), "=&v"(vp[5]), "=&v"(vp[6]), "=&v"(vp[7]) : "v"(vsbase) : "memory");
        bf16x8 vf[2], vs[2];
        { v4u t0; t0.x = vp[0].x; t0.y = vp[0].y; t0.z = vp[1].x; t0.w = vp[1].y; vf[0] = __builtin_bit_cast(bf16x8, t0); v4u t1; t1.x = vp[4].x; t1.y = vp[4].y; t1.z = vp[5].x; t1.w = vp[5].y; vs[0] = __builtin_bit_cast(bf16x8, t1); }
        { v4u t0; t0.x = vp[2].x; t0.y = vp[2].y; t0.z = vp[3].x; t0.w = vp[3].y; vf[1] = __builtin_bit_cast(bf16x8, t0); v4u t1; t1.x = vp[6].x; t1.y = vp[6].y; t1.z = vp[7].x; t1.w = vp[7].y; vs[1] = __builtin_bit_cast(bf16x8, t1); }
#pragma unroll
        for (int mi = 0; mi < 4; ++mi)
#pragma unroll
            for (int k2 = 0; k2 < 2; ++k2) { const bf16x8 a = *(const LAS bf16x8*)(lds + RT_SS + (16 * mi + fr) * RT_SS_STRIDE + (32 * k2 + 8 * fq) * 2); acc[mi] = mfma16(a, vf[k2], acc[mi]); }
        if (c > 0) {
#pragma unroll
            for (int mi = 0; mi < 4; ++mi)
#pragma unroll
                for (int g = 0; g < 4; ++g) { const int r = b * SEQ + 64 * (c - 1) + 16 * mi + 4 * fq + g; const float v = acc[mi][g];
                    ob[(size_t)r * RET_VW + h * RET_V + 128 * es + 16 * w + fr] = (bf16)(pk2(v, 0.f) & 0xffffu);
                    float sq = v * v; sq += __shfl_xor(sq, 1); sq += __shfl_xor(sq, 2); sq += __shfl_xor(sq, 4); sq += __shfl_xor(sq, 8);
                    if (fr == 0 && accum) atomicAdd(ssqo + (size_t)r * 16 + h, sq); }
        }
#pragma unroll
        for (int dt = 0; dt < 16; ++dt) Sacc[dt] *= cdec;
        { v2u kp[16]; asm volatile("ds_read_b64_tr_b16 %0, %16 offset:0 \n\tds_read_b64_tr_b16 %1, %16 offset:2112 \n\tds_read_b64_tr_b16 %2, %16 offset:16896 \n\tds_read_b64_tr_b16 %3, %16 offset:19008 \n\tds_read_b64_tr_b16 %4, %16 offset:32 \n\tds_read_b64_tr_b16 %5, %16 offset:2144 \n\tds_read_b64_tr_b16 %6, %16 offset:16928 \n\tds_read_b64_tr_b16 %7, %16 offset:19040 \n\tds_read_b64_tr_b16 %8, %16 offset:64 \n\tds_read_b64_tr_b16 %9, %16 offset:2176 \n\tds_read_b64_tr_b16 %10, %16 offset:16960 \n\tds_read_b64_tr_b16 %11, %16 offset:19072 \n\tds_read_b64_tr_b16 %12, %16 offset:96 \n\tds_read_b64_tr_b16 %13, %16 offset:2208 \n\tds_read_b64_tr_b16 %14, %16 offset:16992 \n\tds_read_b64_tr_b16 %15, %16 offset:19104 \n\ts_waitcnt lgkmcnt(0)" : "=&v"(kp[0]), "=&v"(kp[1]), "=&v"(kp[2]), "=&v"(kp[3]), "=&v"(kp[4]), "=&v"(kp[5]), "=&v"(kp[6]), "=&v"(kp[7]), "=&v"(kp[8]), "=&v"(kp[9]), "=&v"(kp[10]), "=&v"(kp[11]), "=&v"(kp[12]), "=&v"(kp[13]), "=&v"(kp[14]), "=&v"(kp[15]) : "v"(kbase) : "memory");
          { v4u aw; aw.x = kp[0].x; aw.y = kp[0].y; aw.z = kp[1].x; aw.w = kp[1].y; Sacc[0] = mfma16(__builtin_bit_cast(bf16x8, aw), vs[0], Sacc[0]); }
          { v4u aw; aw.x = kp[2].x; aw.y = kp[2].y; aw.z = kp[3].x; aw.w = kp[3].y; Sacc[0] = mfma16(__builtin_bit_cast(bf16x8, aw), vs[1], Sacc[0]); }
          { v4u aw; aw.x = kp[4].x; aw.y = kp[4].y; aw.z = kp[5].x; aw.w = kp[5].y; Sacc[1] = mfma16(__builtin_bit_cast(bf16x8, aw), vs[0], Sacc[1]); }
          { v4u aw; aw.x = kp[6].x; aw.y = kp[6].y; aw.z = kp[7].x; aw.w = kp[7].y; Sacc[1] = mfma16(__builtin_bit_cast(bf16x8, aw), vs[1], Sacc[1]); }
          { v4u aw; aw.x = kp[8].x; aw.y = kp[8].y; aw.z = kp[9].x; aw.w = kp[9].y; Sacc[2] = mfma16(__builtin_bit_cast(bf16x8, aw), vs[0], Sacc[2]); }
          { v4u aw; aw.x = kp[10].x; aw.y = kp[10].y; aw.z = kp[11].x; aw.w = kp[11].y; Sacc[2] = mfma16(__builtin_bit_cast(bf16x8, aw), vs[1], Sacc[2]); }
          { v4u aw; aw.x = kp[12].x; aw.y = kp[12].y; aw.z = kp[13].x; aw.w = kp[13].y; Sacc[3] = mfma16(__builtin_bit_cast(bf16x8, aw), vs[0], Sacc[3]); }
          { v4u aw; aw.x = kp[14].x; aw.y = kp[14].y; aw.z = kp[15].x; aw.w = kp[15].y; Sacc[3] = mfma16(__builtin_bit_cast(bf16x8, aw), vs[1], Sacc[3]); }
        }
        { v2u kp[16]; asm volatile("ds_read_b64_tr_b16 %0, %16 offset:128 \n\tds_read_b64_tr_b16 %1, %16 offset:2240 \n\tds_read_b64_tr_b16 %2, %16 offset:17024 \n\tds_read_b64_tr_b16 %3, %16 offset:19136 \n\tds_read_b64_tr_b16 %4, %16 offset:160 \n\tds_read_b64_tr_b16 %5, %16 offset:2272 \n\tds_read_b64_tr_b16 %6, %16 offset:17056 \n\tds_read_b64_tr_b16 %7, %16 offset:19168 \n\tds_read_b64_tr_b16 %8, %16 offset:192 \n\tds_read_b64_tr_b16 %9, %16 offset:2304 \n\tds_read_b64_tr_b16 %10, %16 offset:17088 \n\tds_read_b64_tr_b16 %11, %16 offset:19200 \n\tds_read_b64_tr_b16 %12, %16 offset:224 \n\tds_read_b64_tr_b16 %13, %16 offset:2336 \n\tds_read_b64_tr_b16 %14, %16 offset:17120 \n\tds_read_b64_tr_b16 %15, %16 offset:19232 \n\ts_waitcnt lgkmcnt(0)" : "=&v"(kp[0]), "=&v"(kp[1]), "=&v"(kp[2]), "=&v"(kp[3]), "=&v"(kp[4]), "=&v"(kp[5]), "=&v"(kp[6]), "=&v"(kp[7]), "=&v"(kp[8]), "=&v"(kp[9]), "=&v"(kp[10]), "=&v"(kp[11]), "=&v"(kp[12]), "=&v"(kp[13]), "=&v"(kp[14]), "=&v"(kp[15]) : "v"(kbase) : "memory");
          { v4u aw; aw.x = kp[0].x; aw.y = kp[0].y; aw.z = kp[1].x; aw.w = kp[1].y; Sacc[4] = mfma16(__builtin_bit_cast(bf16x8, aw), vs[0], Sacc[4]); }
          { v4u aw; aw.x = kp[2].x; aw.y = kp[2].y; aw.z = kp[3].x; aw.w = kp[3].y; Sacc[4] = mfma16(__builtin_bit_cast(bf16x8, aw), vs[1], Sacc[4]); }
          { v4u aw; aw.x = kp[4].x; aw.y = kp[4].y; aw.z = kp[5].x; aw.w = kp[5].y; Sacc[5] = mfma16(__builtin_bit_cast(bf16x8, aw), vs[0], Sacc[5]); }
          { v4u aw; aw.x = kp[6].x; aw.y = kp[6].y; aw.z = kp[7].x; aw.w = kp[7].y; Sacc[5] = mfma16(__builtin_bit_cast(bf16x8, aw), vs[1], Sacc[5]); }
          { v4u aw; aw.x = kp[8].x; aw.y = kp[8].y; aw.z = kp[9].x; aw.w = kp[9].y; Sacc[6] = mfma16(__builtin_bit_cast(bf16x8, aw), vs[0], Sacc[6]); }
          { v4u aw; aw.x = kp[10].x; aw.y = kp[10].y; aw.z = kp[11].x; aw.w = kp[11].y; Sacc[6] = mfma16(__builtin_bit_cast(bf16x8, aw), vs[1], Sacc[6]); }
          { v4u aw; aw.x = kp[12].x; aw.y = kp[12].y; aw.z = kp[13].x; aw.w = kp[13].y; Sacc[7] = mfma16(__builtin_bit_cast(bf16x8, aw), vs[0], Sacc[7]); }
          { v4u aw; aw.x = kp[14].x; aw.y = kp[14].y; aw.z = kp[15].x; aw.w = kp[15].y; Sacc[7] = mfma16(__builtin_bit_cast(bf16x8, aw), vs[1], Sacc[7]); }
        }
        { v2u kp[16]; asm volatile("ds_read_b64_tr_b16 %0, %16 offset:256 \n\tds_read_b64_tr_b16 %1, %16 offset:2368 \n\tds_read_b64_tr_b16 %2, %16 offset:17152 \n\tds_read_b64_tr_b16 %3, %16 offset:19264 \n\tds_read_b64_tr_b16 %4, %16 offset:288 \n\tds_read_b64_tr_b16 %5, %16 offset:2400 \n\tds_read_b64_tr_b16 %6, %16 offset:17184 \n\tds_read_b64_tr_b16 %7, %16 offset:19296 \n\tds_read_b64_tr_b16 %8, %16 offset:320 \n\tds_read_b64_tr_b16 %9, %16 offset:2432 \n\tds_read_b64_tr_b16 %10, %16 offset:17216 \n\tds_read_b64_tr_b16 %11, %16 offset:19328 \n\tds_read_b64_tr_b16 %12, %16 offset:352 \n\tds_read_b64_tr_b16 %13, %16 offset:2464 \n\tds_read_b64_tr_b16 %14, %16 offset:17248 \n\tds_read_b64_tr_b16 %15, %16 offset:19360 \n\ts_waitcnt lgkmcnt(0)" : "=&v"(kp[0]), "=&v"(kp[1]), "=&v"(kp[2]), "=&v"(kp[3]), "=&v"(kp[4]), "=&v"(kp[5]), "=&v"(kp[6]), "=&v"(kp[7]), "=&v"(kp[8]), "=&v"(kp[9]), "=&v"(kp[10]), "=&v"(kp[11]), "=&v"(kp[12]), "=&v"(kp[13]), "=&v"(kp[14]), "=&v"(kp[15]) : "v"(kbase) : "memory");
          { v4u aw; aw.x = kp[0].x; aw.y = kp[0].y; aw.z = kp[1].x; aw.w = kp[1].y; Sacc[8] = mfma16(__builtin_bit_cast(bf16x8, aw), vs[0], Sacc[8]); }
          { v4u aw; aw.x = kp[2].x; aw.y = kp[2].y; aw.z = kp[3].x; aw.w = kp[3].y; Sacc[8] = mfma16(__builtin_bit_cast(bf16x8, aw), vs[1], Sacc[8]); }
          { v4u aw; aw.x = kp[4].x; aw.y = kp[4].y; aw.z = kp[5].x; aw.w = kp[5].y; Sacc[9] = mfma16(__builtin_bit_cast(bf16x8, aw), vs[0], Sacc[9]); }
          { v4u aw; aw.x = kp[6].x; aw.y = kp[6].y; aw.z = kp[7].x; aw.w = kp[7].y; Sacc[9] = mfma16(__builtin_bit_cast(bf16x8, aw), vs[1], Sacc[9]); }
          { v4u aw; aw.x = kp[8].x; aw.y = kp[8].y; aw.z = kp[9].x; aw.w = kp[9].y; Sacc[10] = mfma16(__builtin_bit_cast(bf16x8, aw), vs[0], Sacc[10]); }
          { v4u aw; aw.x = kp[10].x; aw.y = kp[10].y; aw.z = kp[11].x; aw.w = kp[11].y; Sacc[10] = mfma16(__builtin_bit_cast(bf16x8, aw), vs[1], Sacc[10]); }
          { v4u aw; aw.x = kp[12].x; aw.y = kp[12].y; aw.z = kp[13].x; aw.w = kp[13].y; Sacc[11] = mfma16(__builtin_bit_cast(bf16x8, aw), vs[0], Sacc[11]); }
          { v4u aw; aw.x = kp[14].x; aw.y = kp[14].y; aw.z = kp[15].x; aw.w = kp[15].y; Sacc[11] = mfma16(__builtin_bit_cast(bf16x8, aw), vs[1], Sacc[11]); }
        }
        { v2u kp[16]; asm volatile("ds_read_b64_tr_b16 %0, %16 offset:384 \n\tds_read_b64_tr_b16 %1, %16 offset:2496 \n\tds_read_b64_tr_b16 %2, %16 offset:17280 \n\tds_read_b64_tr_b16 %3, %16 offset:19392 \n\tds_read_b64_tr_b16 %4, %16 offset:416 \n\tds_read_b64_tr_b16 %5, %16 offset:2528 \n\tds_read_b64_tr_b16 %6, %16 offset:17312 \n\tds_read_b64_tr_b16 %7, %16 offset:19424 \n\tds_read_b64_tr_b16 %8, %16 offset:448 \n\tds_read_b64_tr_b16 %9, %16 offset:2560 \n\tds_read_b64_tr_b16 %10, %16 offset:17344 \n\tds_read_b64_tr_b16 %11, %16 offset:19456 \n\tds_read_b64_tr_b16 %12, %16 offset:480 \n\tds_read_b64_tr_b16 %13, %16 offset:2592 \n\tds_read_b64_tr_b16 %14, %16 offset:17376 \n\tds_read_b64_tr_b16 %15, %16 offset:19488 \n\ts_waitcnt lgkmcnt(0)" : "=&v"(kp[0]), "=&v"(kp[1]), "=&v"(kp[2]), "=&v"(kp[3]), "=&v"(kp[4]), "=&v"(kp[5]), "=&v"(kp[6]), "=&v"(kp[7]), "=&v"(kp[8]), "=&v"(kp[9]), "=&v"(kp[10]), "=&v"(kp[11]), "=&v"(kp[12]), "=&v"(kp[13]), "=&v"(kp[14]), "=&v"(kp[15]) : "v"(kbase) : "memory");
          { v4u aw; aw.x = kp[0].x; aw.y = kp[0].y; aw.z = kp[1].x; aw.w = kp[1].y; Sacc[12] = mfma16(__builtin_bit_cast(bf16x8, aw), vs[0], Sacc[12]); }
          { v4u aw; aw.x = kp[2].x; aw.y = kp[2].y; aw.z = kp[3].x; aw.w = kp[3].y; Sacc[12] = mfma16(__builtin_bit_cast(bf16x8, aw), vs[1], Sacc[12]); }
          { v4u aw; aw.x = kp[4].x; aw.y = kp[4].y; aw.z = kp[5].x; aw.w = kp[5].y; Sacc[13] = mfma16(__builtin_bit_cast(bf16x8, aw), vs[0], Sacc[13]); }
          { v4u aw; aw.x = kp[6].x; aw.y = kp[6].y; aw.z = kp[7].x; aw.w = kp[7].y; Sacc[13] = mfma16(__builtin_bit_cast(bf16x8, aw), vs[1], Sacc[13]); }
          { v4u aw; aw.x = kp[8].x; aw.y = kp[8].y; aw.z = kp[9].x; aw.w = kp[9].y; Sacc[14] = mfma16(__builtin_bit_cast(bf16x8, aw), vs[0], Sacc[14]); }
          { v4u aw; aw.x = kp[10].x; aw.y = kp[10].y; aw.z = kp[11].x; aw.w = kp[11].y; Sacc[14] = mfma16(__builtin_bit_cast(bf16x8, aw), vs[1], Sacc[14]); }
          { v4u aw; aw.x = kp[12].x; aw.y = kp[12].y; aw.z = kp[13].x; aw.w = kp[13].y; Sacc[15] = mfma16(__builtin_bit_cast(bf16x8, aw), vs[0], Sacc[15]); }
          { v4u aw; aw.x = kp[14].x; aw.y = kp[14].y; aw.z = kp[15].x; aw.w = kp[15].y; Sacc[15] = mfma16(__builtin_bit_cast(bf16x8, aw), vs[1], Sacc[15]); }
        }
    }
#undef RT_PREFETCH
    __syncthreads();
}
__device__ __forceinline__ void p7_retention(Frame& F, const Args& A, bool accum) {
    for (int item = blockIdx.x; item < NB * RET_H * 4; item += F.G) ret_item(F, A, item >> 6, (item >> 2) & 15, item & 3, accum);
}
__device__ __forceinline__ void p8_gate(Frame& F, const Args& A) {
    const bf16* z1 = (const bf16*)(F.ws + WS_Z); bf16* ob = (bf16*)(F.ws + WS_Y1); const float* ssqo = (const float*)(F.ws + WS_SSQO); const float* gain = A.in[17];
    const size_t total = (size_t)MTOK * (RET_VW / 8), stride = (size_t)F.G * NTHREADS;
    for (size_t idx = (size_t)blockIdx.x * NTHREADS + F.tid; idx < total; idx += stride) {
        const int r = (int)(idx >> 10), c = (int)(idx & 1023) * 8, hd = c >> 9;
        const v4u gw = *(const GAS v4u*)(z1 + (size_t)r * RET_IN + 16384 + c); const v4u ow = *(const GAS v4u*)(ob + (size_t)r * RET_VW + c);
        const f32x4 g0 = *(const GAS f32x4*)(gain + c), g1 = *(const GAS f32x4*)(gain + c + 4);
        const float rs = 1.0f / sqrtf(ssqo[(size_t)r * 16 + hd] * (1.0f / 512.0f) + RMS_EPS);
        float gf[8], of[8], y[8]; unpack8(gw, gf); unpack8(ow, of);
#pragma unroll
        for (int e = 0; e < 8; ++e) { const float gn = e < 4 ? g0[e] : g1[e - 4]; y[e] = gf[e] * sigmoidf_fast(gf[e]) * (of[e] * rs * gn); }
        *(GAS v4u*)(ob + (size_t)r * RET_VW + c) = pack8f(y);
    }
}


__device__ __forceinline__ void meta_fixup(Frame& F, const float* Hmeta, bf16* XB, float* ssq) {
    __syncthreads();
    if (F.MISC[4] != 0u) {
        __builtin_amdgcn_fence(__ATOMIC_ACQUIRE, "agent"); asm volatile("s_waitcnt vmcnt(0)" ::: "memory");
        for (int row = F.wave; row < NB * NMETA; row += NWAVES) { const float* hrow = Hmeta + (size_t)row * DM; bf16* xrow = XB + (size_t)(MTOK + row) * DM; float s = 0.f;
#pragma unroll 4
            for (int j = 0; j < 16; ++j) { const int e = (F.lane + 64 * j) * 4; const f32x4 v = *(const GAS f32x4*)(hrow + e);
                s += (v.x * v.x + v.y * v.y) + (v.z * v.z + v.w * v.w); v2u w; w.x = pk2(v.x, v.y); w.y = pk2(v.z, v.w); *(GAS v2u*)(xrow + e) = w; }
            s = wave_sum(s);
            if (F.lane == 0) ssq[MTOK + row] = s; }
        __syncthreads();
        if (F.tid == 0) F.MISC[4] = 0u;
    }
    __syncthreads();
}

__global__ void __launch_bounds__(NTHREADS, 2) hybrid_fwd(Args args) {
    extern __shared__ __attribute__((aligned(16))) unsigned char lds_raw[];
    Frame F;
    F.lds = (LAS unsigned char*)lds_raw;
    F.MISC = (volatile LAS unsigned*)(F.lds + MISC_OFF);
    F.tid = threadIdx.x; F.lane = F.tid & 63; F.wave = __builtin_amdgcn_readfirstlane(F.tid >> 6);
    F.G = gridDim.x; F.ws = args.ws;
    if (F.tid < 64) F.MISC[F.tid] = 0u;
    __syncthreads();
    unsigned* ctl = (unsigned*)(F.ws + WS_CTL);
#if !MK_PER_PHASE
    const XcdBarrier bar = xcd_barrier_post(ctl + CW_BAR, F.MISC + 8);
#define GRID_BAR() xcd_barrier(bar)
#else
#define GRID_BAR() do { } while (0)
#endif
    const int lo = args.ph_lo, hi = args.ph_hi;
#ifndef PHASE_MASK
#define PHASE_MASK 0xFFF
#endif
#define IN(k) ((((PHASE_MASK) >> (k)) & 1) && lo <= (k) && (k) < hi)
#define BOTH(k) (IN(k) && IN((k) + 1))
#ifndef REPEAT_MASK
#define REPEAT_MASK 0
#endif
#define REPS(k) (1 + (((REPEAT_MASK) >> (k)) & 1))
    unsigned char* ws = F.ws;
    bf16* XB = (bf16*)(ws + WS_XB); float* Htok = args.out; float* Hmeta = (float*)(ws + WS_HMETA); bf16* Z = (bf16*)(ws + WS_Z); bf16* Y0 = (bf16*)(ws + WS_Y0); bf16* Y1 = (bf16*)(ws + WS_Y1);
    float* SSQ0 = (float*)(ws + WS_SSQ0); float* SSQ1 = (float*)(ws + WS_SSQ1); float* SSQ2 = (float*)(ws + WS_SSQ2); float* SSQ3 = (float*)(ws + WS_SSQ3);
    const int c = (int)blockIdx.x;

    if (IN(0)) { for (int rep = 0; rep < REPS(0); ++rep) p0_prologue(F, args); if (BOTH(0)) GRID_BAR(); }
    if (IN(1)) {
        pg8::Gemm g{XB, (const bf16*)(ws + WS_WIN0), MP, 41 * 256, DM}; pg8::StaticOrder S; S.init(MP, 41 * 256, DM, F.G, c);
        pg8::EpiIn0 E{Z, (float*)(ws + WS_FBUF), SSQ0};
        pg8::gemm_phase<pg8::EpiIn0, pg8::StaticOrder, true, true>(F.lds, g, S, E); if (REPS(1) > 1) { pg8::gemm_phase<pg8::EpiIn0, pg8::StaticOrder, true, true>(F.lds, g, S, E); }
        if (BOTH(1)) GRID_BAR();
    }
    if (IN(2)) { p2_mixer0(F, args, 0); if (REPS(2) > 1) { GRID_BAR(); p2_mixer0(F, args, 1); } if (BOTH(2)) GRID_BAR(); }
    if (IN(3)) {
        pg8::Gemm g{Y0, (const bf16*)(ws + WS_WOUT0), MP, DM, DM}; pg8::SplitMetaOrder S; S.init2(DM, DM, F.G, c, ctl + CW_TK3, F.MISC + 4);
        pg8::EpiRes E{Htok, Hmeta, XB, SSQ1, DM / 64};
        pg8::gemm_phase<pg8::EpiRes, pg8::SplitMetaOrder, true, true>(F.lds, g, S, E);
        meta_fixup(F, Hmeta, XB, SSQ1);
        if (BOTH(3)) GRID_BAR();
    }
    if (IN(4)) {
        pg8::Gemm g{XB, (const bf16*)(ws + WS_WGU0), MP, 2 * DFF, DM}; pg8::StaticOrder S; S.init(MP, 2 * DFF, DM, F.G, c);
        pg8::EpiGU E{Z, SSQ1};
        pg8::gemm_phase<pg8::EpiGU, pg8::StaticOrder, true, true>(F.lds, g, S, E); if (REPS(4) > 1) { pg8::gemm_phase<pg8::EpiGU, pg8::StaticOrder, true, true>(F.lds, g, S, E); }
        if (BOTH(4)) GRID_BAR();
    }
    if (IN(5)) {
        pg8::Gemm g{Z, (const bf16*)(ws + WS_WD0), MP, DM, DFF}; pg8::SplitMetaOrder S; S.init2(DM, DFF, F.G, c, ctl + CW_TK5, F.MISC + 4);
        pg8::EpiRes E{Htok, Hmeta, XB, SSQ2, DFF / 64};
        pg8::gemm_phase<pg8::EpiRes, pg8::SplitMetaOrder, true, true>(F.lds, g, S, E);
        meta_fixup(F, Hmeta, XB, SSQ2);
        if (BOTH(5)) GRID_BAR();
    }
    if (IN(6)) {
        pg8::Gemm g{XB, (const bf16*)(ws + WS_WIN1), MP, RET_IN, DM}; pg8::StaticOrder S; S.init(MP, RET_IN, DM, F.G, c);
        pg8::EpiIn1 E{Z, SSQ2};
        pg8::gemm_phase<pg8::EpiIn1, pg8::StaticOrder, true, true>(F.lds, g, S, E); if (REPS(6) > 1) { pg8::gemm_phase<pg8::EpiIn1, pg8::StaticOrder, true, true>(F.lds, g, S, E); }
        if (BOTH(6)) GRID_BAR();
    }
    if (IN(7)) { p7_retention(F, args, true); if (REPS(7) > 1) p7_retention(F, args, false); if (BOTH(7)) GRID_BAR(); }
    if (IN(8)) { p8_gate(F, args); if (BOTH(8)) GRID_BAR(); }
    if (IN(9)) {
        pg8::Gemm g{Y1, (const bf16*)(ws + WS_WOUT1), MTOK, DM, RET_VW}; pg8::StaticOrder S; S.init(MTOK, DM, RET_VW, F.G, c);
        pg8::EpiRes E{Htok, Hmeta, XB, SSQ3, RET_VW / 64};
        pg8::gemm_phase<pg8::EpiRes, pg8::StaticOrder, true, true>(F.lds, g, S, E);
        if (BOTH(9)) GRID_BAR();
    }
    if (IN(10)) {
        pg8::Gemm g{XB, (const bf16*)(ws + WS_WGU1), MTOK, 2 * DFF, DM}; pg8::StaticOrder S; S.init(MTOK, 2 * DFF, DM, F.G, c);
        pg8::EpiGU E{Z, SSQ3};
        pg8::gemm_phase<pg8::EpiGU, pg8::StaticOrder, true, true>(F.lds, g, S, E); if (REPS(10) > 1) { pg8::gemm_phase<pg8::EpiGU, pg8::StaticOrder, true, true>(F.lds, g, S, E); }
        if (BOTH(10)) GRID_BAR();
    }
    if (IN(11)) {
        pg8::Gemm g{Z, (const bf16*)(ws + WS_WD1), MTOK, DM, DFF}; pg8::StaticOrder S; S.init(MTOK, DM, DFF, F.G, c);
        pg8::EpiFinal E{args.out};
        pg8::gemm_phase<pg8::EpiFinal, pg8::StaticOrder, true, true>(F.lds, g, S, E);
    }
#undef IN
#undef BOTH
}

extern "C" void kernel_launch(void* const* d_in, const int* in_sizes, int n_in, void* d_out, int out_size, void* d_ws, size_t ws_size, hipStream_t stream) {
    static int grid = 0;
    if (grid == 0) {
        if (n_in != 23 || in_sizes[0] != MTOK * DM || out_size != MTOK * DM || ws_size < WS_END) { fprintf(stderr, "kernel_launch: unexpected shapes (n_in %d, in0 %d, out %d, ws %zu < %zu); nothing launched\n", n_in, n_in > 0 ? in_sizes[0] : -1, out_size, ws_size, (size_t)WS_END); grid = -1; return; }
        int dev = 0, cus = 0, per_cu = 0;
        if (hipGetDevice(&dev) != hipSuccess || hipDeviceGetAttribute(&cus, hipDeviceAttributeMultiprocessorCount, dev) != hipSuccess) { fprintf(stderr, "kernel_launch: device query failed\n"); grid = -1; return; }
        if (hipFuncSetAttribute((const void*)hybrid_fwd, hipFuncAttributeMaxDynamicSharedMemorySize, LDS_BYTES) != hipSuccess) { fprintf(stderr, "kernel_launch: hipFuncSetAttribute failed\n"); grid = -1; return; }
        if (hipOccupancyMaxActiveBlocksPerMultiprocessor(&per_cu, (const void*)hybrid_fwd, NTHREADS, LDS_BYTES) != hipSuccess || per_cu < 1) { fprintf(stderr, "kernel_launch: occupancy query reports %d workgroups per CU\n", per_cu); }
        (void)hipGetLastError();
        grid = cus;
    }
    if (grid < 0) return;
    if (hipMemsetAsync((char*)d_ws + WS_CTL, 0, CTL_ZERO_BYTES, stream) != hipSuccess) { fprintf(stderr, "kernel_launch: memset failed\n"); return; }
    Args a{};
    for (int i = 0; i < 23; ++i) a.in[i] = (const float*)d_in[i];
    a.out = (float*)d_out; a.ws = (unsigned char*)d_ws;
#if MK_PER_PHASE
    for (int p = 0; p < NPHASES; ++p) { a.ph_lo = p; a.ph_hi = p + 1; hipLaunchKernelGGL(hybrid_fwd, dim3(grid), dim3(NTHREADS), LDS_BYTES, stream, a); }
#else
    a.ph_lo = 0; a.ph_hi = NPHASES;
    hipLaunchKernelGGL(hybrid_fwd, dim3(grid), dim3(NTHREADS), LDS_BYTES, stream, a);
#endif
    const hipError_t le = hipPeekAtLastError();
    if (le != hipSuccess) fprintf(stderr, "kernel_launch: launch failed: %s\n", hipGetErrorName(le));
}
```

Before: 14.15 ms.

## Fold RMSNorm gains into activations, prefetch weight-transpose and LRU loads, parallel-scan LRU

The RMSNorm gain multiply moves out of the bf16 weight conversion and into the activation writes (residual epilogue, prologue row copy, meta fixup), so the weight transposes no longer need a gain. The weight-transpose loop now double-buffers its global loads across sub-chunks. The LRU item prefetches the next chunk's conv inputs and gate values into registers, and replaces the shared-memory SA/SB sequential scan with a warp-shuffle parallel scan. The p8 gate is restructured to batch four rows per thread with hoisted gain loads. A macro lets weight conversion move into the prologue. These changes raise register pressure, and the LRU scan rewrite could change rounding.

```diff
diff --git a/kernel.hip b/kernel.hip
--- a/kernel.hip
+++ b/kernel.hip
@@ -85,7 +85,7 @@
 };
 struct EpiRes {
     static constexpr bool PERM = true, AFTER_DRAIN = false;
-    float* Htok; float* Hmeta; bf16_t* XB; float* ssq_out; int K_TILES;
+    float* Htok; float* Hmeta; bf16_t* XB; float* ssq_out; int K_TILES; const float* gnext;
     __device__ __forceinline__ void operator()(const f32x4 (&acc)[2][2][4][2], const Unit& u, int wr, int wc, int fr, int fq) const {
         const int row0 = u.pm * BM + wr * 64 + fr, col0 = u.pn * BM + wc * 32 + 8 * fq;
         if (u.pm == MTOK / BM && u.kn != K_TILES) {
@@ -100,13 +100,16 @@
                             for (int j = 0; j < 4; ++j) atomicAdd(hp + bj * HALF + 4 * n + j, acc[0][bj][m][n][j]); } }
             return; }
         float* H = u.pm < MTOK / BM ? Htok : Hmeta - (size_t)MTOK * DM;
+        f32x4 gn[2][2];
+#pragma unroll
+        for (int bj = 0; bj < 2; ++bj) { gn[bj][0] = *(const f32x4*)(gnext + col0 + bj * HALF); gn[bj][1] = *(const f32x4*)(gnext + col0 + bj * HALF + 4); }
 #pragma unroll
         for (int ai = 0; ai < 2; ++ai)
 #pragma unroll
             for (int m = 0; m < 4; ++m) { const int r = row0 + ai * HALF + m * 16; float* hp = H + (size_t)r * DM + col0; bf16_t* xp = XB + (size_t)r * DM + col0; float s = 0.f;
 #pragma unroll
                 for (int bj = 0; bj < 2; ++bj) { const f32x4 v0 = *(const f32x4*)(hp + bj * HALF) + acc[ai][bj][m][0], v1 = *(const f32x4*)(hp + bj * HALF + 4) + acc[ai][bj][m][1];
-                    *(f32x4*)(hp + bj * HALF) = v0; *(f32x4*)(hp + bj * HALF + 4) = v1; *(u32x4*)(xp + bj * HALF) = pack8(v0, v1);
+                    *(f32x4*)(hp + bj * HALF) = v0; *(f32x4*)(hp + bj * HALF + 4) = v1; *(u32x4*)(xp + bj * HALF) = pack8(v0 * gn[bj][0], v1 * gn[bj][1]);
                     s += (v0[0] * v0[0] + v0[1] * v0[1]) + (v0[2] * v0[2] + v0[3] * v0[3]) + (v1[0] * v1[0] + v1[1] * v1[1]) + (v1[2] * v1[2] + v1[3] * v1[3]); }
                 s += __shfl_xor(s, 16); s += __shfl_xor(s, 32);
                 if (fq == 0) atomicAdd(ssq_out + r, s);
@@ -429,34 +432,34 @@
 }
 
 template <int MODE, int KCH>
-__device__ __forceinline__ void p0_tr(const float* W, int K, int N, const float* gain, bf16* WT, LAS unsigned* tile, int item, int lane) {
+__device__ __forceinline__ void p0_tr(const float* W, int K, int N, bf16* WT, LAS unsigned* tile, int item, int lane) {
     const int nnb = (N + 63) / 64, kc = item / nnb, nb = item - kc * nnb, k0 = kc * KCH, n0 = nb * 64;
     const int kq = lane >> 4, nq = lane & 15; const int n = n0 + 4 * nq; const bool ok = n < N;
     const float* src = W + (size_t)(k0 + 2 * kq) * N + (ok ? n : 0);
     const int nr = lane >> 3, kch = lane & 7;
+    f32x4 va[8][2], vb[8][2];
+#define P0_LOAD(v, sub) do { _Pragma("unroll") for (int i = 0; i < 8; ++i) { const float* p_ = src + (size_t)(64 * (sub) + 8 * i) * N; v[i][0] = *(const GAS f32x4*)p_; v[i][1] = *(const GAS f32x4*)(p_ + N); } } while (0)
+#define P0_PROC(v, sub) do { const int kb = k0 + 64 * (sub); \
+        _Pragma("unroll") for (int i = 0; i < 8; ++i) { \
+            _Pragma("unroll") for (int c = 0; c < 4; ++c) tile[(4 * nq + c) * 33 + 4 * i + kq] = pk2(v[i][0][c], v[i][1][c]); } \
+        LDS_WAIT(); asm volatile("" ::: "memory"); \
+        _Pragma("unroll") for (int st = 0; st < 8; ++st) { const int row = 8 * st + nr; const LAS unsigned* tp = tile + row * 33 + 4 * kch; \
+            v4u o; o.x = tp[0]; o.y = tp[1]; o.z = tp[2]; o.w = tp[3]; \
+            const int ng = n0 + row; const int drow = MODE == 0 ? ng : (MODE == 1 ? 256 * (ng >> 7) + (ng & 127) : 256 * (ng >> 7) + 128 + (ng & 127)); \
+            if (ng < N) *(GAS v4u*)(WT + (size_t)drow * K + kb + 8 * kch) = o; } \
+        LDS_WAIT(); asm volatile("" ::: "memory"); } while (0)
+    P0_LOAD(va, 0);
 #pragma unroll 1
-    for (int sub = 0; sub < KCH / 64; ++sub) {
-        const int kb = k0 + 64 * sub;
-#pragma unroll
-        for (int half = 0; half < 2; ++half) {
-            f32x4 v[4][2];
-#pragma unroll
-            for (int i = 0; i < 4; ++i) { const float* p = src + (size_t)(64 * sub + 32 * half + 8 * i) * N; v[i][0] = *(const GAS f32x4*)p; v[i][1] = *(const GAS f32x4*)(p + N); }
-#pragma unroll
-            for (int i = 0; i < 4; ++i) { float g0 = 1.f, g1 = 1.f; if (gain) { g0 = gain[kb + 32 * half + 8 * i + 2 * kq]; g1 = gain[kb + 32 * half + 8 * i + 2 * kq + 1]; }
-#pragma unroll
-                for (int c = 0; c < 4; ++c) tile[(4 * nq + c) * 33 + 16 * half + 4 * i + kq] = pk2(v[i][0][c] * g0, v[i][1][c] * g1); }
-        }
-        LDS_WAIT(); asm volatile("" ::: "memory");
-#pragma unroll
-        for (int st = 0; st < 8; ++st) { const int row = 8 * st + nr; const LAS unsigned* tp = tile + row * 33 + 4 * kch;
-            v4u o; o.x = tp[0]; o.y = tp[1]; o.z = tp[2]; o.w = tp[3];
-            const int ng = n0 + row; const int drow = MODE == 0 ? ng : (MODE == 1 ? 256 * (ng >> 7) + (ng & 127) : 256 * (ng >> 7) + 128 + (ng & 127));
-            if (ng < N) *(GAS v4u*)(WT + (size_t)drow * K + kb + 8 * kch) = o; }
-        LDS_WAIT(); asm volatile("" ::: "memory");
-    }
-}
-__device__ __forceinline__ void p0_row(Frame& F, const float* x, const float* meta, float* out, int r) {
+    for (int sub = 0; sub < KCH / 64; sub += 2) {
+        P0_LOAD(vb, sub + 1);
+        P0_PROC(va, sub);
+        if (sub + 2 < KCH / 64) P0_LOAD(va, sub + 2);
+        P0_PROC(vb, sub + 1);
+    }
+#undef P0_LOAD
+#undef P0_PROC
+}
+__device__ __forceinline__ void p0_row(Frame& F, const float* x, const float* meta, const float* gain, float* out, int r) {
     float* hrow = h_row(out, F.ws, r); bf16* xrow = (bf16*)(F.ws + WS_XB) + (size_t)r * DM;
     const float* src = r < MTOK ? x + (size_t)r * DM : meta + (size_t)((r - MTOK) & 15) * DM;
     const bool pad = r >= MTOK + NB * NMETA;
@@ -465,25 +468,28 @@
     for (int j = 0; j < 16; ++j) { const int e = (F.lane + 64 * j) * 4;
         f32x4 v = pad ? (f32x4){0.f, 0.f, 0.f, 0.f} : *(const GAS f32x4*)(src + e);
         s += (v.x * v.x + v.y * v.y) + (v.z * v.z + v.w * v.w);
-        *(GAS f32x4*)(hrow + e) = v; v2u w; w.x = pk2(v.x, v.y); w.y = pk2(v.z, v.w); *(GAS v2u*)(xrow + e) = w; }
+        *(GAS f32x4*)(hrow + e) = v; const f32x4 gn = *(const GAS f32x4*)(gain + e); v2u w; w.x = pk2(v.x * gn.x, v.y * gn.y); w.y = pk2(v.z * gn.z, v.w * gn.w); *(GAS v2u*)(xrow + e) = w; }
     s = wave_sum(s);
     if (F.lane == 0) ((float*)(F.ws + WS_SSQ0))[r] = s;
 }
+#ifndef CONV_IN_P2
+#define CONV_IN_P2 1
+#endif
 constexpr int P0_KC = 256;
 constexpr int CV_G = 172 * (DM / P0_KC), CV_D = 64 * (DFF / P0_KC), CV_IN1 = 384 * (DM / P0_KC), CV_O1 = 64 * (RET_VW / P0_KC);
 constexpr int CV_FINE = 2 * (2 * CV_G + CV_D) + CV_IN1 + CV_O1;
-constexpr int CV_PER = 32, N_CONV = (CV_FINE + CV_PER - 1) / CV_PER;
+constexpr int CV_PER = 32, N_CONV = CONV_IN_P2 ? (CV_FINE + CV_PER - 1) / CV_PER : 0;
 struct ConvPtrs { const float *wg, *wu, *wd, *win1, *wo1, *fnorm, *cnorm; };
 __device__ __forceinline__ void conv_fine_b2(unsigned char* ws, LAS unsigned* tile, const ConvPtrs P, int it, int lane) {
     int r = it;
-    if (r < CV_G) { p0_tr<1, P0_KC>(P.wg, DM, DFF, P.fnorm, (bf16*)(ws + WS_WGU0), tile, r, lane); return; } r -= CV_G;
-    if (r < CV_G) { p0_tr<2, P0_KC>(P.wu, DM, DFF, P.fnorm, (bf16*)(ws + WS_WGU0), tile, r, lane); return; } r -= CV_G;
-    if (r < CV_D) { p0_tr<0, P0_KC>(P.wd, DFF, DM, nullptr, (bf16*)(ws + WS_WD0), tile, r, lane); return; } r -= CV_D;
-    if (r < CV_IN1) { p0_tr<0, P0_KC>(P.win1, DM, RET_IN, P.cnorm, (bf16*)(ws + WS_WIN1), tile, r, lane); return; } r -= CV_IN1;
-    if (r < CV_O1) { p0_tr<0, P0_KC>(P.wo1, RET_VW, DM, nullptr, (bf16*)(ws + WS_WOUT1), tile, r, lane); return; } r -= CV_O1;
-    if (r < CV_G) { p0_tr<1, P0_KC>(P.wg + (size_t)DM * DFF, DM, DFF, P.fnorm + DM, (bf16*)(ws + WS_WGU1), tile, r, lane); return; } r -= CV_G;
-    if (r < CV_G) { p0_tr<2, P0_KC>(P.wu + (size_t)DM * DFF, DM, DFF, P.fnorm + DM, (bf16*)(ws + WS_WGU1), tile, r, lane); return; } r -= CV_G;
-    p0_tr<0, P0_KC>(P.wd + (size_t)DFF * DM, DFF, DM, nullptr, (bf16*)(ws + WS_WD1), tile, r, lane);
+    if (r < CV_G) { p0_tr<1, P0_KC>(P.wg, DM, DFF, (bf16*)(ws + WS_WGU0), tile, r, lane); return; } r -= CV_G;
+    if (r < CV_G) { p0_tr<2, P0_KC>(P.wu, DM, DFF, (bf16*)(ws + WS_WGU0), tile, r, lane); return; } r -= CV_G;
+    if (r < CV_D) { p0_tr<0, P0_KC>(P.wd, DFF, DM, (bf16*)(ws + WS_WD0), tile, r, lane); return; } r -= CV_D;
+    if (r < CV_IN1) { p0_tr<0, P0_KC>(P.win1, DM, RET_IN, (bf16*)(ws + WS_WIN1), tile, r, lane); return; } r -= CV_IN1;
+    if (r < CV_O1) { p0_tr<0, P0_KC>(P.wo1, RET_VW, DM, (bf16*)(ws + WS_WOUT1), tile, r, lane); return; } r -= CV_O1;
+    if (r < CV_G) { p0_tr<1, P0_KC>(P.wg + (size_t)DM * DFF, DM, DFF, (bf16*)(ws + WS_WGU1), tile, r, lane); return; } r -= CV_G;
+    if (r < CV_G) { p0_tr<2, P0_KC>(P.wu + (size_t)DM * DFF, DM, DFF, (bf16*)(ws + WS_WGU1), tile, r, lane); return; } r -= CV_G;
+    p0_tr<0, P0_KC>(P.wd + (size_t)DFF * DM, DFF, DM, (bf16*)(ws + WS_WD1), tile, r, lane);
 }
 __device__ __forceinline__ void conv_item(unsigned char* ws, LAS unsigned char* ldsb, ConvPtrs P, int ci, int wave, int lane) {
     LAS unsigned* tile = (LAS unsigned*)(ldsb + wave * 8448);
@@ -497,23 +503,27 @@
     constexpr int NITEMS = I_IN0 + I_SQ + 2 * I_BD;
     for (int it = gw; it < NITEMS; it += NGW) {
         int r = it;
-        if (r < I_IN0) { p0_tr<0, KC>(A.in[3], DM, AB_IN, A.in[2], (bf16*)(ws + WS_WIN0), tile, r, F.lane); continue; } r -= I_IN0;
-        if (r < I_SQ) { p0_tr<0, KC>(A.in[14], DM, DM, nullptr, (bf16*)(ws + WS_WOUT0), tile, r, F.lane); continue; } r -= I_SQ;
-        if (r < I_BD) { const int blk = r >> 1; p0_tr<0, 128>(A.in[7] + (size_t)blk * 16384, 128, 128, nullptr, (bf16*)(ws + WS_WAT) + (size_t)blk * 16384, tile, r & 1, F.lane); continue; } r -= I_BD;
-        { const int blk = r >> 1; p0_tr<0, 128>(A.in[9] + (size_t)blk * 16384, 128, 128, nullptr, (bf16*)(ws + WS_WXT) + (size_t)blk * 16384, tile, r & 1, F.lane); }
-    }
-    for (int m = gw; m < MP; m += NGW) p0_row(F, A.in[0], A.in[1], A.out, m);
+        if (r < I_IN0) { p0_tr<0, KC>(A.in[3], DM, AB_IN, (bf16*)(ws + WS_WIN0), tile, r, F.lane); continue; } r -= I_IN0;
+        if (r < I_SQ) { p0_tr<0, KC>(A.in[14], DM, DM, (bf16*)(ws + WS_WOUT0), tile, r, F.lane); continue; } r -= I_SQ;
+        if (r < I_BD) { const int blk = r >> 1; p0_tr<0, 128>(A.in[7] + (size_t)blk * 16384, 128, 128, (bf16*)(ws + WS_WAT) + (size_t)blk * 16384, tile, r & 1, F.lane); continue; } r -= I_BD;
+        { const int blk = r >> 1; p0_tr<0, 128>(A.in[9] + (size_t)blk * 16384, 128, 128, (bf16*)(ws + WS_WXT) + (size_t)blk * 16384, tile, r & 1, F.lane); }
+    }
+#if !CONV_IN_P2
+    { const ConvPtrs CP{A.in[20], A.in[21], A.in[22], A.in[16], A.in[18], A.in[19], A.in[15]};
+      for (int it = gw; it < CV_FINE; it += NGW) conv_fine_b2(ws, tile, CP, it, F.lane); }
+#endif
+    for (int m = gw; m < MP; m += NGW) p0_row(F, A.in[0], A.in[1], A.in[2], A.out, m);
 }
 
 __device__ __forceinline__ float sigmoidf_fast(float x) { return __builtin_amdgcn_rcpf(1.0f + __expf(-x)); }
 __device__ __forceinline__ float gelu_tanh(float g) { const float z = 0.7978845608028654f * (g + 0.044715f * g * g * g); const float e = __expf(2.0f * z); return 0.5f * g * (2.0f - 2.0f * __builtin_amdgcn_rcpf(e + 1.0f)); }
 
-constexpr int LRU_XA = 0, LRU_XA_STRIDE = 272, LRU_XF = 17408, LRU_XF_STRIDE = 132  , LRU_SA = 51200, LRU_SB = 83968, LRU_CARRY = 116736;
+constexpr int LRU_XA = 0, LRU_STRIDE = 272, LRU_XF = 17408, LRU_XF_STRIDE = 132  , LRU_GT = 51200, LRU_YT = 68608;
 __device__ __forceinline__ void lru_item(Frame& F, const Args& A, int b, int n) {
     const bf16* z0 = (const bf16*)(F.ws + WS_Z); bf16* y0 = (bf16*)(F.ws + WS_Y0);
     const int tid = F.tid, lane = F.lane, w = F.wave, fr = lane & 15, fq = lane >> 4;
     LAS unsigned char* lds = F.lds;
-    LAS float* XF = (LAS float*)(lds + LRU_XF); LAS float* SA = (LAS float*)(lds + LRU_SA); LAS float* SB = (LAS float*)(lds + LRU_SB); LAS float* CARRY = (LAS float*)(lds + LRU_CARRY);
+    LAS float* XF = (LAS float*)(lds + LRU_XF);
     const int c8 = (tid & 15) * 8, r4 = tid >> 4;
     const int ch0 = n * 128 + c8;
     float cw[4][8], cb[8];
@@ -528,28 +538,29 @@
     { const bf16* wat = (const bf16*)(F.ws + WS_WAT) + ((size_t)n * 128 + 16 * w + fr) * 128 + 8 * fq; const bf16* wxt = (const bf16*)(F.ws + WS_WXT) + ((size_t)n * 128 + 16 * w + fr) * 128 + 8 * fq;
 #pragma unroll
       for (int ks = 0; ks < 4; ++ks) { bwa[ks] = *(const bf16x8*)(wat + 32 * ks); bwx[ks] = *(const bf16x8*)(wxt + 32 * ks); } }
-    if (tid < 128) CARRY[tid] = 0.f;
+    float hc = 0.f;
+    v4u xr[2][4], gv[2];
+#define LRU_LOAD(tau) do { _Pragma("unroll") for (int q = 0; q < 2; ++q) { const int t = 64 * (tau) + r4 + 32 * q - 48; \
+            gv[q] = (v4u){0u, 0u, 0u, 0u}; if (t >= 0) gv[q] = *(const GAS v4u*)(z0 + (size_t)row_of(b, t) * AB_Z + LRU_W + ch0); \
+            _Pragma("unroll") for (int j = 0; j < 4; ++j) { const int tj = t - 3 + j; xr[q][j] = (v4u){0u, 0u, 0u, 0u}; if (tj >= 0) xr[q][j] = *(const GAS v4u*)(z0 + (size_t)row_of(b, tj) * AB_Z + ch0); } } } while (0)
+    LRU_LOAD(0);
     for (int tau = 0; tau < 65; ++tau) {
-        v4u gv[2];
 #pragma unroll
         for (int q = 0; q < 2; ++q) {
-            const int rr = r4 + 32 * q, t = 64 * tau + rr - 48;
+            const int rr = r4 + 32 * q;
             float xc[8];
 #pragma unroll
             for (int e = 0; e < 8; ++e) xc[e] = cb[e];
-            gv[q] = (v4u){0u, 0u, 0u, 0u};
-            if (t >= 0) {
-                gv[q] = *(const GAS v4u*)(z0 + (size_t)row_of(b, t) * AB_Z + LRU_W + ch0);
-#pragma unroll
-                for (int j = 0; j < 4; ++j) { const int tj = t - 3 + j;
-                    if (tj >= 0) { const v4u xv = *(const GAS v4u*)(z0 + (size_t)row_of(b, tj) * AB_Z + ch0); float xf[8]; unpack8(xv, xf);
-#pragma unroll
-                        for (int e = 0; e < 8; ++e) xc[e] += cw[j][e] * xf[e]; } }
-            }
-            *(LAS v4u*)(lds + LRU_XA + rr * LRU_XA_STRIDE + c8 * 2) = pack8f(xc);
+#pragma unroll
+            for (int j = 0; j < 4; ++j) { float xf[8]; unpack8(xr[q][j], xf);
+#pragma unroll
+                for (int e = 0; e < 8; ++e) xc[e] += cw[j][e] * xf[e]; }
+            *(LAS v4u*)(lds + LRU_XA + rr * LRU_STRIDE + c8 * 2) = pack8f(xc);
             *(LAS f32x4*)(XF + rr * LRU_XF_STRIDE + c8) = (f32x4){xc[0], xc[1], xc[2], xc[3]};
             *(LAS f32x4*)(XF + rr * LRU_XF_STRIDE + c8 + 4) = (f32x4){xc[4], xc[5], xc[6], xc[7]};
-        }
+            *(LAS v4u*)(lds + LRU_GT + rr * LRU_STRIDE + c8 * 2) = gv[q];
+        }
+        if (tau < 64) LRU_LOAD(tau + 1);
         __syncthreads();
         f32x4 accr[4], acci[4];
 #pragma unroll
@@ -557,43 +568,49 @@
 #pragma unroll
         for (int m = 0; m < 4; ++m)
 #pragma unroll
-            for (int ks = 0; ks < 4; ++ks) { const bf16x8 a = *(const LAS bf16x8*)(lds + LRU_XA + (16 * m + fr) * LRU_XA_STRIDE + (32 * ks + 8 * fq) * 2);
+            for (int ks = 0; ks < 4; ++ks) { const bf16x8 a = *(const LAS bf16x8*)(lds + LRU_XA + (16 * m + fr) * LRU_STRIDE + (32 * ks + 8 * fq) * 2);
                 accr[m] = mfma16(a, bwa[ks], accr[m]); acci[m] = mfma16(a, bwx[ks], acci[m]); }
-#pragma unroll
-        for (int m = 0; m < 4; ++m)
-#pragma unroll
-            for (int g = 0; g < 4; ++g) { const int rr = 16 * m + 4 * fq + g, d = 16 * w + fr;
+        const int d = 16 * w + fr;
+#pragma unroll
+        for (int m = 0; m < 4; ++m) {
+            float av[4], bv[4];
+#pragma unroll
+            for (int g = 0; g < 4; ++g) { const int rr = 16 * m + 4 * fq + g;
                 const float rg = sigmoidf_fast(accr[m][g] + ba), ig = sigmoidf_fast(acci[m][g] + bx);
-                const float la = cneg * rg; const float av = __expf(la); const float mult = sqrtf(fmaxf(1.0f - __expf(2.0f * la), 0.f));
-                float bv = mult * (ig * XF[rr * LRU_XF_STRIDE + d]);
-                if (tau == 0 && rr < 48) bv = 0.f;
-                SA[rr * 128 + d] = av; SB[rr * 128 + d] = bv; }
+                const float la = cneg * rg; av[g] = __expf(la); const float mult = sqrtf(fmaxf(1.0f - __expf(2.0f * la), 0.f));
+                bv[g] = mult * (ig * XF[rr * LRU_XF_STRIDE + d]);
+                if (tau == 0 && rr < 48) bv[g] = 0.f; }
+            float P = av[0] * av[1], H = bv[0] * av[1] + bv[1]; P *= av[2]; H = H * av[2] + bv[2]; P *= av[3]; H = H * av[3] + bv[3];
+            { const float P1 = __shfl_up(P, 16), H1 = __shfl_up(H, 16); if (fq >= 1) { H = P * H1 + H; P = P1 * P; } }
+            { const float P2 = __shfl_up(P, 32), H2 = __shfl_up(H, 32); if (fq >= 2) { H = P * H2 + H; P = P2 * P; } }
+            float Pe = __shfl_up(P, 16), He = __shfl_up(H, 16); if (fq == 0) { Pe = 1.f; He = 0.f; }
+            float h = Pe * hc + He;
+            float hv[4];
+#pragma unroll
+            for (int g = 0; g < 4; ++g) { h = av[g] * h + bv[g]; hv[g] = h; }
+            hc = __shfl(h, 48 + fr);
+#pragma unroll
+            for (int g = 0; g < 4; ++g) { const int rr = 16 * m + 4 * fq + g;
+                const float gt = bf2f(*(const LAS unsigned short*)(lds + LRU_GT + rr * LRU_STRIDE + d * 2));
+                *(LAS unsigned short*)(lds + LRU_YT + rr * LRU_STRIDE + d * 2) = (unsigned short)(pk2(hv[g] * gelu_tanh(gt), 0.f) & 0xffffu); }
+        }
         __syncthreads();
-        if (tid < 128) { float h = CARRY[tid];
-#pragma unroll 8
-            for (int rr = 0; rr < 64; ++rr) { h = SA[rr * 128 + tid] * h + SB[rr * 128 + tid]; SB[rr * 128 + tid] = h; }
-            CARRY[tid] = h; }
-        __syncthreads();
-#pragma unroll
-        for (int q = 0; q < 2; ++q) {
-            const int rr = r4 + 32 * q, t = 64 * tau + rr - 48;
-            if (t >= 0) { float gf[8], o[8]; unpack8(gv[q], gf);
-                const f32x4 h0 = *(const LAS f32x4*)(SB + rr * 128 + c8), h1 = *(const LAS f32x4*)(SB + rr * 128 + c8 + 4);
-#pragma unroll
-                for (int e = 0; e < 4; ++e) { o[e] = h0[e] * gelu_tanh(gf[e]); o[e + 4] = h1[e] * gelu_tanh(gf[e + 4]); }
-                *(GAS v4u*)(y0 + (size_t)row_of(b, t) * DM + ch0) = pack8f(o); }
-        }
-    }
+#pragma unroll
+        for (int q = 0; q < 2; ++q) { const int rr = r4 + 32 * q, t = 64 * tau + rr - 48;
+            if (t >= 0) *(GAS v4u*)(y0 + (size_t)row_of(b, t) * DM + ch0) = *(const LAS v4u*)(lds + LRU_YT + rr * LRU_STRIDE + c8 * 2); }
+    }
+#undef LRU_LOAD
     __syncthreads();
 }
 
-constexpr int AT_KT = 0, AT_STRIDE = 272, AT_VN = 17408, AT_CUM = 34816, AT_SCAN = 52224;
+constexpr int AT_STRIDE = 272, AT_TILE = 64 * AT_STRIDE, AT_KT = 0, AT_VN = 2 * AT_TILE, AT_RSK = 4 * AT_TILE, AT_CUM = AT_RSK + 512, AT_SCAN = AT_CUM + 4352 * 4;
+static_assert(AT_SCAN + 64 <= RING_BYTES, "attention LDS map");
 __device__ __forceinline__ float log_sigmoid(float x) { return fminf(x, 0.f) - log1pf(__expf(-fabsf(x))); }
 __device__ __forceinline__ void attn_item(Frame& F, const Args& A, int b, int h, int j) {
     const bf16* z0 = (const bf16*)(F.ws + WS_Z); bf16* y0 = (bf16*)(F.ws + WS_Y0); const float* fbuf = (const float*)(F.ws + WS_FBUF);
     const int tid = F.tid, lane = F.lane, w = F.wave, fr = lane & 15, fq = lane >> 4;
     LAS unsigned char* lds = F.lds;
-    LAS float* CUM = (LAS float*)(lds + AT_CUM); LAS float* SCAN = (LAS float*)(lds + AT_SCAN);
+    LAS float* CUM = (LAS float*)(lds + AT_CUM); LAS float* SCAN = (LAS float*)(lds + AT_SCAN); LAS float* RSK = (LAS float*)(lds + AT_RSK);
     constexpr float LOG2E = 1.4426950408889634f;
     const int nT = NMETA + 256 * j;
     { const float bf_h = A.in[4][h];
@@ -609,9 +626,8 @@
       for (int k = 0; k < w; ++k) off += SCAN[k];
 #pragma unroll
       for (int e = 0; e < 9; ++e) { const int t = 9 * tid + e; if (t < nT) CUM[t + 240] = (off + loc[e]) * LOG2E; }
-      if (tid < 240) CUM[tid] = 0.f;
-      __syncthreads(); }
-    bf16x8 qf[2][4]; float bq[2];
+      if (tid < 240) CUM[tid] = 0.f; }
+    bf16x8 qf[2][4];
     const int ubase = 256 * j + 32 * w;
 #pragma unroll
     for (int m = 0; m < 2; ++m) {
@@ -627,9 +643,8 @@
 #pragma unroll
         for (int ks = 0; ks < 4; ++ks) { float o[8];
 #pragma unroll
-            for (int e = 0; e < 8; ++e) o[e] = qv[ks][e] * rs * A.in[12][32 * ks + 8 * fq + e];
+            for (int e = 0; e < 8; ++e) o[e] = qv[ks][e] * rs * (A.in[12][32 * ks + 8 * fq + e] * A.in[13][32 * ks + 8 * fq + e]);
             const v4u pk = pack8f(o); qf[m][ks] = __builtin_bit_cast(bf16x8, pk); }
-        bq[m] = CUM[u];
     }
     f32x4 O[2][8]; float mrow[2], lrow[2];
 #pragma unroll
@@ -641,29 +656,23 @@
     const int skey = tid >> 3, sdc = (tid & 7) * 16;
     const unsigned vbase = (unsigned)(size_t)lds + AT_VN + (4u * fq + ((unsigned)(lane & 15) >> 2)) * AT_STRIDE + 8u * (unsigned)(lane & 3);
     v4u kreg[2], vreg[2];
-    { const int t = 64 * 3 + skey - 240; const int r = row_of(b, t < 0 ? 0 : t); const bf16* kp = z0 + (size_t)r * AB_Z + 6144 + 128 * h + sdc; const bf16* vp = z0 + (size_t)r * AB_Z + 8192 + 128 * h + sdc;
-      kreg[0] = *(const GAS v4u*)(kp); kreg[1] = *(const GAS v4u*)(kp + 8); vreg[0] = *(const GAS v4u*)(vp); vreg[1] = *(const GAS v4u*)(vp + 8); }
+#define AT_LOAD(i_) do { const int t_ = 64 * (i_) + skey - 240; const int r_ = row_of(b, t_ < 0 ? 0 : t_); const bf16* kp_ = z0 + (size_t)r_ * AB_Z + 6144 + 128 * h + sdc; const bf16* vp_ = z0 + (size_t)r_ * AB_Z + 8192 + 128 * h + sdc; \
+        kreg[0] = *(const GAS v4u*)(kp_); kreg[1] = *(const GAS v4u*)(kp_ + 8); vreg[0] = *(const GAS v4u*)(vp_); vreg[1] = *(const GAS v4u*)(vp_ + 8); } while (0)
+#define AT_STAGE(buf_) do { float a8_[8], b8_[8]; unpack8(kreg[0], a8_); unpack8(kreg[1], b8_); float s_ = 0.f; \
+        _Pragma("unroll") for (int e = 0; e < 8; ++e) s_ += a8_[e] * a8_[e] + b8_[e] * b8_[e]; \
+        s_ += __shfl_xor(s_, 1); s_ += __shfl_xor(s_, 2); s_ += __shfl_xor(s_, 4); \
+        if ((tid & 7) == 0) RSK[(buf_) * 64 + skey] = 1.0f / sqrtf(s_ * (1.0f / 128.0f) + RMS_EPS); \
+        *(LAS v4u*)(lds + AT_KT + (buf_) * AT_TILE + skey * AT_STRIDE + sdc * 2) = kreg[0]; *(LAS v4u*)(lds + AT_KT + (buf_) * AT_TILE + skey * AT_STRIDE + sdc * 2 + 16) = kreg[1]; \
+        *(LAS v4u*)(lds + AT_VN + (buf_) * AT_TILE + skey * AT_STRIDE + sdc * 2) = vreg[0]; *(LAS v4u*)(lds + AT_VN + (buf_) * AT_TILE + skey * AT_STRIDE + sdc * 2 + 16) = vreg[1]; } while (0)
+    AT_LOAD(3); AT_STAGE(1);
+    if (imax > 3) AT_LOAD(4);
+    __syncthreads();
+    float bq[2];
+#pragma unroll
+    for (int m = 0; m < 2; ++m) bq[m] = CUM[ubase + 16 * m + fr];
     for (int i = 3; i <= imax; ++i) {
-        __syncthreads();
-        { float kv[16]; { float a8[8], b8[8]; unpack8(kreg[0], a8); unpack8(kreg[1], b8);
-#pragma unroll
-            for (int e = 0; e < 8; ++e) { kv[e] = a8[e]; kv[8 + e] = b8[e]; } }
-          float s = 0.f;
-#pragma unroll
-          for (int e = 0; e < 16; ++e) s += kv[e] * kv[e];
-          s += __shfl_xor(s, 1); s += __shfl_xor(s, 2); s += __shfl_xor(s, 4);
-          const float rs = 1.0f / sqrtf(s * (1.0f / 128.0f) + RMS_EPS);
-          float o0[8], o1[8];
-          { const f32x4 g0 = *(const GAS f32x4*)(A.in[13] + sdc), g1 = *(const GAS f32x4*)(A.in[13] + sdc + 4), g2 = *(const GAS f32x4*)(A.in[13] + sdc + 8), g3 = *(const GAS f32x4*)(A.in[13] + sdc + 12);
-#pragma unroll
-          for (int e = 0; e < 4; ++e) { o0[e] = kv[e] * rs * g0[e]; o0[4 + e] = kv[4 + e] * rs * g1[e]; o1[e] = kv[8 + e] * rs * g2[e]; o1[4 + e] = kv[12 + e] * rs * g3[e]; } }
-          *(LAS v4u*)(lds + AT_KT + skey * AT_STRIDE + sdc * 2) = pack8f(o0);
-          *(LAS v4u*)(lds + AT_KT + skey * AT_STRIDE + sdc * 2 + 16) = pack8f(o1);
-          *(LAS v4u*)(lds + AT_VN + skey * AT_STRIDE + sdc * 2) = vreg[0];
-          *(LAS v4u*)(lds + AT_VN + skey * AT_STRIDE + sdc * 2 + 16) = vreg[1]; }
-        __syncthreads();
-        if (i < imax) { const int t = 64 * (i + 1) + skey - 240; const int r = row_of(b, t); const bf16* kp = z0 + (size_t)r * AB_Z + 6144 + 128 * h + sdc; const bf16* vp = z0 + (size_t)r * AB_Z + 8192 + 128 * h + sdc;
-            kreg[0] = *(const GAS v4u*)(kp); kreg[1] = *(const GAS v4u*)(kp + 8); vreg[0] = *(const GAS v4u*)(vp); vreg[1] = *(const GAS v4u*)(vp + 8); }
+        const int buf = i & 1;
+        if (i < imax) { AT_STAGE(buf ^ 1); if (i + 1 < imax) AT_LOAD(i + 2); }
         if (64 * i <= ubase + 31) {
             f32x4 S[2][4];
 #pragma unroll
@@ -673,11 +682,11 @@
 #pragma unroll
             for (int nt = 0; nt < 4; ++nt)
 #pragma unroll
-                for (int ks = 0; ks < 4; ++ks) { const bf16x8 kf = *(const LAS bf16x8*)(lds + AT_KT + (16 * nt + fr) * AT_STRIDE + (32 * ks + 8 * fq) * 2);
+                for (int ks = 0; ks < 4; ++ks) { const bf16x8 kf = *(const LAS bf16x8*)(lds + AT_KT + buf * AT_TILE + (16 * nt + fr) * AT_STRIDE + (32 * ks + 8 * fq) * 2);
                     S[0][nt] = mfma16(kf, qf[0][ks], S[0][nt]); S[1][nt] = mfma16(kf, qf[1][ks], S[1][nt]); }
-            f32x4 bk[4];
-#pragma unroll
-            for (int nt = 0; nt < 4; ++nt) bk[nt] = *(const LAS f32x4*)(CUM + 64 * i + 16 * nt + 4 * fq);
+            f32x4 bk[4], rk[4];
+#pragma unroll
+            for (int nt = 0; nt < 4; ++nt) { bk[nt] = *(const LAS f32x4*)(CUM + 64 * i + 16 * nt + 4 * fq); rk[nt] = *(const LAS f32x4*)(RSK + buf * 64 + 16 * nt + 4 * fq); }
             const bool need_mask = (i == 3) || (64 * i + 63 > ubase);
             bf16x8 pb[2][2];
 #pragma unroll
@@ -687,7 +696,7 @@
 #pragma unroll
                 for (int nt = 0; nt < 4; ++nt)
 #pragma unroll
-                    for (int g = 0; g < 4; ++g) { float sv = S[m][nt][g] + (bq[m] - bk[nt][g]);
+                    for (int g = 0; g < 4; ++g) { float sv = S[m][nt][g] * rk[nt][g] + (bq[m] - bk[nt][g]);
                         if (need_mask) { const int uk = 64 * i + 16 * nt + 4 * fq + g; if (uk > uq || uk < 240) sv = -__builtin_inff(); }
                         S[m][nt][g] = sv; mx = fmaxf(mx, sv); }
                 mx = fmaxf(mx, __shfl_xor(mx, 16)); mx = fmaxf(mx, __shfl_xor(mx, 32));
@@ -699,13 +708,15 @@
 #pragma unroll
                     for (int g = 0; g < 4; ++g) { const float p = __builtin_amdgcn_exp2f(S[m][nt][g] - mn); ps += p; S[m][nt][g] = p; }
                 lrow[m] = lrow[m] * alpha + ps;
-#pragma unroll
-                for (int dt = 0; dt < 8; ++dt) O[m][dt] *= alpha;
+                if (!__all(alpha == 1.0f)) {
+#pragma unroll
+                    for (int dt = 0; dt < 8; ++dt) O[m][dt] *= alpha; }
 #pragma unroll
                 for (int k2 = 0; k2 < 2; ++k2) { v4u pw; pw.x = pk2(S[m][2 * k2][0], S[m][2 * k2][1]); pw.y = pk2(S[m][2 * k2][2], S[m][2 * k2][3]); pw.z = pk2(S[m][2 * k2 + 1][0], S[m][2 * k2 + 1][1]); pw.w = pk2(S[m][2 * k2 + 1][2], S[m][2 * k2 + 1][3]);
                     pb[m][k2] = __builtin_bit_cast(bf16x8, pw); }
             }
-            { v2u vp[16]; asm volatile("ds_read_b64_tr_b16 %0, %16 offset:0 \n\tds_read_b64_tr_b16 %1, %16 offset:4352 \n\tds_read_b64_tr_b16 %2, %16 offset:8704 \n\tds_read_b64_tr_b16 %3, %16 offset:13056 \n\tds_read_b64_tr_b16 %4, %16 offset:32 \n\tds_read_b64_tr_b16 %5, %16 offset:4384 \n\tds_read_b64_tr_b16 %6, %16 offset:8736 \n\tds_read_b64_tr_b16 %7, %16 offset:13088 \n\tds_read_b64_tr_b16 %8, %16 offset:64 \n\tds_read_b64_tr_b16 %9, %16 offset:4416 \n\tds_read_b64_tr_b16 %10, %16 offset:8768 \n\tds_read_b64_tr_b16 %11, %16 offset:13120 \n\tds_read_b64_tr_b16 %12, %16 offset:96 \n\tds_read_b64_tr_b16 %13, %16 offset:4448 \n\tds_read_b64_tr_b16 %14, %16 offset:8800 \n\tds_read_b64_tr_b16 %15, %16 offset:13152 \n\ts_waitcnt lgkmcnt(0)" : "=&v"(vp[0]), "=&v"(vp[1]), "=&v"(vp[2]), "=&v"(vp[3]), "=&v"(vp[4]), "=&v"(vp[5]), "=&v"(vp[6]), "=&v"(vp[7]), "=&v"(vp[8]), "=&v"(vp[9]), "=&v"(vp[10]), "=&v"(vp[11]), "=&v"(vp[12]), "=&v"(vp[13]), "=&v"(vp[14]), "=&v"(vp[15]) : "v"(vbase) : "memory");
+            const unsigned vb = vbase + (unsigned)(buf * AT_TILE);
+            { v2u vp[16]; asm volatile("ds_read_b64_tr_b16 %0, %16 offset:0 \n\tds_read_b64_tr_b16 %1, %16 offset:4352 \n\tds_read_b64_tr_b16 %2, %16 offset:8704 \n\tds_read_b64_tr_b16 %3, %16 offset:13056 \n\tds_read_b64_tr_b16 %4, %16 offset:32 \n\tds_read_b64_tr_b16 %5, %16 offset:4384 \n\tds_read_b64_tr_b16 %6, %16 offset:8736 \n\tds_read_b64_tr_b16 %7, %16 offset:13088 \n\tds_read_b64_tr_b16 %8, %16 offset:64 \n\tds_read_b64_tr_b16 %9, %16 offset:4416 \n\tds_read_b64_tr_b16 %10, %16 offset:8768 \n\tds_read_b64_tr_b16 %11, %16 offset:13120 \n\tds_read_b64_tr_b16 %12, %16 offset:96 \n\tds_read_b64_tr_b16 %13, %16 offset:4448 \n\tds_read_b64_tr_b16 %14, %16 offset:8800 \n\tds_read_b64_tr_b16 %15, %16 offset:13152 \n\ts_waitcnt lgkmcnt(0)" : "=&v"(vp[0]), "=&v"(vp[1]), "=&v"(vp[2]), "=&v"(vp[3]), "=&v"(vp[4]), "=&v"(vp[5]), "=&v"(vp[6]), "=&v"(vp[7]), "=&v"(vp[8]), "=&v"(vp[9]), "=&v"(vp[10]), "=&v"(vp[11]), "=&v"(vp[12]), "=&v"(vp[13]), "=&v"(vp[14]), "=&v"(vp[15]) : "v"(vb) : "memory");
               { v4u aw; aw.x = vp[0].x; aw.y = vp[0].y; aw.z = vp[1].x; aw.w = vp[1].y; const bf16x8 vfr = __builtin_bit_cast(bf16x8, aw); O[0][0] = mfma16(vfr, pb[0][0], O[0][0]); O[1][0] = mfma16(vfr, pb[1][0], O[1][0]); }
               { v4u aw; aw.x = vp[2].x; aw.y = vp[2].y; aw.z = vp[3].x; aw.w = vp[3].y; const bf16x8 vfr = __builtin_bit_cast(bf16x8, aw); O[0][0] = mfma16(vfr, pb[0][1], O[0][0]); O[1][0] = mfma16(vfr, pb[1][1], O[1][0]); }
               { v4u aw; aw.x = vp[4].x; aw.y = vp[4].y; aw.z = vp[5].x; aw.w = vp[5].y; const bf16x8 vfr = __builtin_bit_cast(bf16x8, aw); O[0][1] = mfma16(vfr, pb[0][0], O[0][1]); O[1][1] = mfma16(vfr, pb[1][0], O[1][1]); }
@@ -715,7 +726,7 @@
               { v4u aw; aw.x = vp[12].x; aw.y = vp[12].y; aw.z = vp[13].x; aw.w = vp[13].y; const bf16x8 vfr = __builtin_bit_cast(bf16x8, aw); O[0][3] = mfma16(vfr, pb[0][0], O[0][3]); O[1][3] = mfma16(vfr, pb[1][0], O[1][3]); }
               { v4u aw; aw.x = vp[14].x; aw.y = vp[14].y; aw.z = vp[15].x; aw.w = vp[15].y; const bf16x8 vfr = __builtin_bit_cast(bf16x8, aw); O[0][3] = mfma16(vfr, pb[0][1], O[0][3]); O[1][3] = mfma16(vfr, pb[1][1], O[1][3]); }
             }
-            { v2u vp[16]; asm volatile("ds_read_b64_tr_b16 %0, %16 offset:128 \n\tds_read_b64_tr_b16 %1, %16 offset:4480 \n\tds_read_b64_tr_b16 %2, %16 offset:8832 \n\tds_read_b64_tr_b16 %3, %16 offset:13184 \n\tds_read_b64_tr_b16 %4, %16 offset:160 \n\tds_read_b64_tr_b16 %5, %16 offset:4512 \n\tds_read_b64_tr_b16 %6, %16 offset:8864 \n\tds_read_b64_tr_b16 %7, %16 offset:13216 \n\tds_read_b64_tr_b16 %8, %16 offset:192 \n\tds_read_b64_tr_b16 %9, %16 offset:4544 \n\tds_read_b64_tr_b16 %10, %16 offset:8896 \n\tds_read_b64_tr_b16 %11, %16 offset:13248 \n\tds_read_b64_tr_b16 %12, %16 offset:224 \n\tds_read_b64_tr_b16 %13, %16 offset:4576 \n\tds_read_b64_tr_b16 %14, %16 offset:8928 \n\tds_read_b64_tr_b16 %15, %16 offset:13280 \n\ts_waitcnt lgkmcnt(0)" : "=&v"(vp[0]), "=&v"(vp[1]), "=&v"(vp[2]), "=&v"(vp[3]), "=&v"(vp[4]), "=&v"(vp[5]), "=&v"(vp[6]), "=&v"(vp[7]), "=&v"(vp[8]), "=&v"(vp[9]), "=&v"(vp[10]), "=&v"(vp[11]), "=&v"(vp[12]), "=&v"(vp[13]), "=&v"(vp[14]), "=&v"(vp[15]) : "v"(vbase) : "memory");
+            { v2u vp[16]; asm volatile("ds_read_b64_tr_b16 %0, %16 offset:128 \n\tds_read_b64_tr_b16 %1, %16 offset:4480 \n\tds_read_b64_tr_b16 %2, %16 offset:8832 \n\tds_read_b64_tr_b16 %3, %16 offset:13184 \n\tds_read_b64_tr_b16 %4, %16 offset:160 \n\tds_read_b64_tr_b16 %5, %16 offset:4512 \n\tds_read_b64_tr_b16 %6, %16 offset:8864 \n\tds_read_b64_tr_b16 %7, %16 offset:13216 \n\tds_read_b64_tr_b16 %8, %16 offset:192 \n\tds_read_b64_tr_b16 %9, %16 offset:4544 \n\tds_read_b64_tr_b16 %10, %16 offset:8896 \n\tds_read_b64_tr_b16 %11, %16 offset:13248 \n\tds_read_b64_tr_b16 %12, %16 offset:224 \n\tds_read_b64_tr_b16 %13, %16 offset:4576 \n\tds_read_b64_tr_b16 %14, %16 offset:8928 \n\tds_read_b64_tr_b16 %15, %16 offset:13280 \n\ts_waitcnt lgkmcnt(0)" : "=&v"(vp[0]), "=&v"(vp[1]), "=&v"(vp[2]), "=&v"(vp[3]), "=&v"(vp[4]), "=&v"(vp[5]), "=&v"(vp[6]), "=&v"(vp[7]), "=&v"(vp[8]), "=&v"(vp[9]), "=&v"(vp[10]), "=&v"(vp[11]), "=&v"(vp[12]), "=&v"(vp[13]), "=&v"(vp[14]), "=&v"(vp[15]) : "v"(vb) : "memory");
               { v4u aw; aw.x = vp[0].x; aw.y = vp[0].y; aw.z = vp[1].x; aw.w = vp[1].y; const bf16x8 vfr = __builtin_bit_cast(bf16x8, aw); O[0][4] = mfma16(vfr, pb[0][0], O[0][4]); O[1][4] = mfma16(vfr, pb[1][0], O[1][4]); }
               { v4u aw; aw.x = vp[2].x; aw.y = vp[2].y; aw.z = vp[3].x; aw.w = vp[3].y; const bf16x8 vfr = __builtin_bit_cast(bf16x8, aw); O[0][4] = mfma16(vfr, pb[0][1], O[0][4]); O[1][4] = mfma16(vfr, pb[1][1], O[1][4]); }
               { v4u aw; aw.x = vp[4].x; aw.y = vp[4].y; aw.z = vp[5].x; aw.w = vp[5].y; const bf16x8 vfr = __builtin_bit_cast(bf16x8, aw); O[0][5] = mfma16(vfr, pb[0][0], O[0][5]); O[1][5] = mfma16(vfr, pb[1][0], O[1][5]); }
@@ -726,7 +737,10 @@
               { v4u aw; aw.x = vp[14].x; aw.y = vp[14].y; aw.z = vp[15].x; aw.w = vp[15].y; const bf16x8 vfr = __builtin_bit_cast(bf16x8, aw); O[0][7] = mfma16(vfr, pb[0][1], O[0][7]); O[1][7] = mfma16(vfr, pb[1][1], O[1][7]); }
             }
         }
-    }
+        __syncthreads();
+    }
+#undef AT_LOAD
+#undef AT_STAGE
 #pragma unroll
     for (int m = 0; m < 2; ++m) {
         float l = lrow[m]; l += __shfl_xor(l, 16); l += __shfl_xor(l, 32);
@@ -735,7 +749,6 @@
 #pragma unroll
             for (int dt = 0; dt < 8; ++dt) { v2u o; o.x = pk2(O[m][dt][0] * il, O[m][dt][1] * il); o.y = pk2(O[m][dt][2] * il, O[m][dt][3] * il); *(GAS v2u*)(op + 16 * dt) = o; } }
     }
-    __syncthreads();
 }
 
 __device__ __forceinline__ int p2_fetch(Frame& F, gu32* qctr) {
@@ -906,28 +919,32 @@
 }
 __device__ __forceinline__ void p8_gate(Frame& F, const Args& A) {
     const bf16* z1 = (const bf16*)(F.ws + WS_Z); bf16* ob = (bf16*)(F.ws + WS_Y1); const float* ssqo = (const float*)(F.ws + WS_SSQO); const float* gain = A.in[17];
-    const size_t total = (size_t)MTOK * (RET_VW / 8), stride = (size_t)F.G * NTHREADS;
-    for (size_t idx = (size_t)blockIdx.x * NTHREADS + F.tid; idx < total; idx += stride) {
-        const int r = (int)(idx >> 10), c = (int)(idx & 1023) * 8, hd = c >> 9;
-        const v4u gw = *(const GAS v4u*)(z1 + (size_t)r * RET_IN + 16384 + c); const v4u ow = *(const GAS v4u*)(ob + (size_t)r * RET_VW + c);
-        const f32x4 g0 = *(const GAS f32x4*)(gain + c), g1 = *(const GAS f32x4*)(gain + c + 4);
-        const float rs = 1.0f / sqrtf(ssqo[(size_t)r * 16 + hd] * (1.0f / 512.0f) + RMS_EPS);
-        float gf[8], of[8], y[8]; unpack8(gw, gf); unpack8(ow, of);
-#pragma unroll
-        for (int e = 0; e < 8; ++e) { const float gn = e < 4 ? g0[e] : g1[e - 4]; y[e] = gf[e] * sigmoidf_fast(gf[e]) * (of[e] * rs * gn); }
-        *(GAS v4u*)(ob + (size_t)r * RET_VW + c) = pack8f(y);
-    }
-}
-
-
-__device__ __forceinline__ void meta_fixup(Frame& F, const float* Hmeta, bf16* XB, float* ssq) {
+    const int gt = blockIdx.x * NTHREADS + F.tid, nthr = F.G * NTHREADS;
+    const int c = (gt & 1023) * 8, hd = c >> 9, rstep = nthr >> 10, r0 = (gt >> 10) < rstep ? (gt >> 10) : MTOK;
+    const f32x4 g0 = *(const GAS f32x4*)(gain + c), g1 = *(const GAS f32x4*)(gain + c + 4);
+    for (int r = r0; r < MTOK; r += 4 * rstep) {
+        v4u gw[4], ow[4]; float ss[4];
+#pragma unroll
+        for (int k = 0; k < 4; ++k) { const int rr = r + k * rstep; if (rr < MTOK) { gw[k] = *(const GAS v4u*)(z1 + (size_t)rr * RET_IN + 16384 + c); ow[k] = *(const GAS v4u*)(ob + (size_t)rr * RET_VW + c); ss[k] = ssqo[(size_t)rr * 16 + hd]; } }
+#pragma unroll
+        for (int k = 0; k < 4; ++k) { const int rr = r + k * rstep; if (rr < MTOK) {
+            const float rs = 1.0f / sqrtf(ss[k] * (1.0f / 512.0f) + RMS_EPS);
+            float gf[8], of[8], y[8]; unpack8(gw[k], gf); unpack8(ow[k], of);
+#pragma unroll
+            for (int e = 0; e < 8; ++e) { const float gn = e < 4 ? g0[e] : g1[e - 4]; y[e] = gf[e] * sigmoidf_fast(gf[e]) * (of[e] * rs * gn); }
+            *(GAS v4u*)(ob + (size_t)rr * RET_VW + c) = pack8f(y); } }
+    }
+}
+
+
+__device__ __forceinline__ void meta_fixup(Frame& F, const float* Hmeta, bf16* XB, float* ssq, const float* gain) {
     __syncthreads();
     if (F.MISC[4] != 0u) {
         __builtin_amdgcn_fence(__ATOMIC_ACQUIRE, "agent"); asm volatile("s_waitcnt vmcnt(0)" ::: "memory");
         for (int row = F.wave; row < NB * NMETA; row += NWAVES) { const float* hrow = Hmeta + (size_t)row * DM; bf16* xrow = XB + (size_t)(MTOK + row) * DM; float s = 0.f;
 #pragma unroll 4
             for (int j = 0; j < 16; ++j) { const int e = (F.lane + 64 * j) * 4; const f32x4 v = *(const GAS f32x4*)(hrow + e);
-                s += (v.x * v.x + v.y * v.y) + (v.z * v.z + v.w * v.w); v2u w; w.x = pk2(v.x, v.y); w.y = pk2(v.z, v.w); *(GAS v2u*)(xrow + e) = w; }
+                s += (v.x * v.x + v.y * v.y) + (v.z * v.z + v.w * v.w); const f32x4 gn = *(const GAS f32x4*)(gain + e); v2u w; w.x = pk2(v.x * gn.x, v.y * gn.y); w.y = pk2(v.z * gn.z, v.w * gn.w); *(GAS v2u*)(xrow + e) = w; }
             s = wave_sum(s);
             if (F.lane == 0) ssq[MTOK + row] = s; }
         __syncthreads();
@@ -967,7 +984,7 @@
     float* SSQ0 = (float*)(ws + WS_SSQ0); float* SSQ1 = (float*)(ws + WS_SSQ1); float* SSQ2 = (float*)(ws + WS_SSQ2); float* SSQ3 = (float*)(ws + WS_SSQ3);
     const int c = (int)blockIdx.x;
 
-    if (IN(0)) { for (int rep = 0; rep < REPS(0); ++rep) p0_prologue(F, args); if (BOTH(0)) GRID_BAR(); }
+    if (IN(0)) { p0_prologue(F, args); if (REPS(0) > 1) p0_prologue(F, args); if (BOTH(0)) GRID_BAR(); }
     if (IN(1)) {
         pg8::Gemm g{XB, (const bf16*)(ws + WS_WIN0), MP, 41 * 256, DM}; pg8::StaticOrder S; S.init(MP, 41 * 256, DM, F.G, c);
         pg8::EpiIn0 E{Z, (float*)(ws + WS_FBUF), SSQ0};
@@ -977,9 +994,9 @@
     if (IN(2)) { p2_mixer0(F, args, 0); if (REPS(2) > 1) { GRID_BAR(); p2_mixer0(F, args, 1); } if (BOTH(2)) GRID_BAR(); }
     if (IN(3)) {
         pg8::Gemm g{Y0, (const bf16*)(ws + WS_WOUT0), MP, DM, DM}; pg8::SplitMetaOrder S; S.init2(DM, DM, F.G, c, ctl + CW_TK3, F.MISC + 4);
-        pg8::EpiRes E{Htok, Hmeta, XB, SSQ1, DM / 64};
+        pg8::EpiRes E{Htok, Hmeta, XB, SSQ1, DM / 64, args.in[19]};
         pg8::gemm_phase<pg8::EpiRes, pg8::SplitMetaOrder, true, true>(F.lds, g, S, E);
-        meta_fixup(F, Hmeta, XB, SSQ1);
+        meta_fixup(F, Hmeta, XB, SSQ1, args.in[19]);
         if (BOTH(3)) GRID_BAR();
     }
     if (IN(4)) {
@@ -990,9 +1007,9 @@
     }
     if (IN(5)) {
         pg8::Gemm g{Z, (const bf16*)(ws + WS_WD0), MP, DM, DFF}; pg8::SplitMetaOrder S; S.init2(DM, DFF, F.G, c, ctl + CW_TK5, F.MISC + 4);
-        pg8::EpiRes E{Htok, Hmeta, XB, SSQ2, DFF / 64};
+        pg8::EpiRes E{Htok, Hmeta, XB, SSQ2, DFF / 64, args.in[15]};
         pg8::gemm_phase<pg8::EpiRes, pg8::SplitMetaOrder, true, true>(F.lds, g, S, E);
-        meta_fixup(F, Hmeta, XB, SSQ2);
+        meta_fixup(F, Hmeta, XB, SSQ2, args.in[15]);
         if (BOTH(5)) GRID_BAR();
     }
     if (IN(6)) {
@@ -1005,7 +1022,7 @@
     if (IN(8)) { p8_gate(F, args); if (BOTH(8)) GRID_BAR(); }
     if (IN(9)) {
         pg8::Gemm g{Y1, (const bf16*)(ws + WS_WOUT1), MTOK, DM, RET_VW}; pg8::StaticOrder S; S.init(MTOK, DM, RET_VW, F.G, c);
-        pg8::EpiRes E{Htok, Hmeta, XB, SSQ3, RET_VW / 64};
+        pg8::EpiRes E{Htok, Hmeta, XB, SSQ3, RET_VW / 64, args.in[19] + DM};
         pg8::gemm_phase<pg8::EpiRes, pg8::StaticOrder, true, true>(F.lds, g, S, E);
         if (BOTH(9)) GRID_BAR();
     }
```

New measurement: 14.05 ms. No clear change (-0.7%).
